# Performance work log

Measured on AMD Instinct MI355X. Metric: run time of the kernel, lower is better.

The kernel has to match this reference:

```python
"""One inference step (DEPTH layers) of a hybrid causal decoder: parallel head groups
(Conformer convolution group + RWKV-7 time-mix group) sharing one combined input projection
and one output projection, then cross-attention into 256 memory tokens, then a gated
ConvFFN; every sub-layer is sandwich RMS-normalised.

Inputs
  x_prompt      (BATCH, SEQ, D_MODEL)          new sequences, positions 0..SEQ-1
  x_sample      (DEC_BATCH, DEC_SEQ, D_MODEL)  new tokens at positions PAST_LEN..PAST_LEN+DEC_SEQ-1
  cache_mem_k   (DEPTH, DEC_BATCH, N_MEM, XA_HEADS, XA_HEAD_DIM)  memory keys (contiguous)
  cache_mem_v   (DEPTH, DEC_BATCH, N_MEM, XA_HEADS, XA_HEAD_DIM)  memory values (contiguous)
  state_conv    (DEPTH, DEC_BATCH, CONV_WIDTH-1, C_CONV)          last 30 GLU outputs (conv group)
  state_shift   (DEPTH, DEC_BATCH, N_RWKV_COLS)                   previous token's projected RWKV columns
  state_wkv     (DEPTH, DEC_BATCH, RWKV_HEADS, RWKV_HEAD_DIM, RWKV_HEAD_DIM)  RWKV-7 matrix state [value, key]
  state_ffn     (DEPTH, DEC_BATCH, FFN_CONV_WIDTH-1, 2*D_FF)      last 2 up-projected FFN rows
  mem_prompt    (BATCH, N_MEM, D_MODEL)        memory tokens of the prompt requests
  then per-layer weights with a leading DEPTH axis.

Output tuple
  (y_prompt (BATCH,SEQ,D_MODEL), y_sample (DEC_BATCH,DEC_SEQ,D_MODEL),
   new_conv_prompt (DEPTH,BATCH,CONV_WIDTH-1,C_CONV), new_conv_sample (DEPTH,DEC_BATCH,CONV_WIDTH-1,C_CONV),
   new_shift_prompt (DEPTH,BATCH,N_RWKV_COLS), new_shift_sample (DEPTH,DEC_BATCH,N_RWKV_COLS),
   new_wkv_prompt (DEPTH,BATCH,H,N,N), new_wkv_sample (DEPTH,DEC_BATCH,H,N,N),
   new_ffn_prompt (DEPTH,BATCH,FFN_CONV_WIDTH-1,2*D_FF), new_ffn_sample (DEPTH,DEC_BATCH,FFN_CONV_WIDTH-1,2*D_FF),
   new_mem_k_prompt (DEPTH,BATCH,N_MEM,XA_HEADS,XA_HEAD_DIM), new_mem_v_prompt (same))
"""
import jax, jax.numpy as jnp
from jax import lax

D_MODEL = 2048
BATCH = 4
SEQ = 2048
DEPTH = 1
DEC_BATCH = 128
DEC_SEQ = 8

MIX_WIDTH = D_MODEL
C_CONV = MIX_WIDTH // 2
CONV_WIDTH = 31
RWKV_HEAD_DIM = 64
RWKV_WIDTH = MIX_WIDTH - C_CONV
RWKV_HEADS = RWKV_WIDTH // RWKV_HEAD_DIM
DECAY_LORA = 96
A_LORA = 96
GATE_LORA = 256
N_RWKV_COLS = 3 * RWKV_WIDTH + DECAY_LORA + A_LORA + GATE_LORA
N_IN_COLS = 2 * C_CONV + N_RWKV_COLS
N_MEM = 256
XA_HEADS = 4
XA_HEAD_DIM = D_MODEL // XA_HEADS
D_FF = 11 * D_MODEL // 4
FFN_CONV_WIDTH = 3
RMS_EPS = 1e-6
LN_EPS = 1e-5
GN_EPS = 64e-5


def rms_norm(x, g):
    xf = x.astype(jnp.float32)
    y = xf * lax.rsqrt(jnp.mean(xf * xf, axis=-1, keepdims=True) + RMS_EPS)
    return (y * g.astype(jnp.float32)).astype(x.dtype)


def layer_norm(x, g, b):
    xf = x.astype(jnp.float32)
    mu = jnp.mean(xf, axis=-1, keepdims=True)
    var = jnp.mean(jnp.square(xf - mu), axis=-1, keepdims=True)
    y = (xf - mu) * lax.rsqrt(var + LN_EPS) * g.astype(jnp.float32) + b.astype(jnp.float32)
    return y.astype(x.dtype)


def causal_dwconv(u, past, w, bias):
    k = w.shape[0]
    t = u.shape[1]
    full = jnp.concatenate([past.astype(u.dtype), u], axis=1)
    wf = w.astype(jnp.float32)
    acc = bias.astype(jnp.float32)
    for j in range(k):
        acc = acc + full[:, j:j + t].astype(jnp.float32) * wf[j]
    return acc.astype(u.dtype), full[:, t:]


def wkv_step(S, inp):
    r, w, k, v, a, b = inp
    sa = jnp.einsum('bhij,bhj->bhi', S, a)
    S = S * w[:, :, None, :] + sa[..., None] * b[:, :, None, :] + v[..., None] * k[:, :, None, :]
    y = jnp.einsum('bhij,bhj->bhi', S, r)
    return S, y


def rwkv7_mix(xs, wkv, p):
    f32 = jnp.float32
    b_, t_ = xs.shape[:2]
    W = RWKV_WIDTH
    heads = lambda z: z.reshape(b_, t_, RWKV_HEADS, RWKV_HEAD_DIM)
    r = xs[..., :W].astype(f32)
    k = xs[..., W:2 * W].astype(f32)
    v = xs[..., 2 * W:3 * W].astype(f32)
    o = 3 * W
    wd = xs[..., o:o + DECAY_LORA]
    ad = xs[..., o + DECAY_LORA:o + DECAY_LORA + A_LORA]
    gd = xs[..., o + DECAY_LORA + A_LORA:]
    w_log = -jax.nn.softplus(-(p['w0'] + jnp.tanh(wd) @ p['w_lora']).astype(f32)) - 0.5
    decay = jnp.exp(-jnp.exp(w_log))
    a = jax.nn.sigmoid((p['a0'] + ad @ p['a_lora']).astype(f32))
    g = (jax.nn.sigmoid(gd) @ p['g_lora']).astype(f32)
    kk = heads(k * p['k_k'].astype(f32))
    kk = kk / jnp.maximum(jnp.sqrt(jnp.sum(kk * kk, axis=-1, keepdims=True)), 1e-12)
    k = k * (1.0 + (a - 1.0) * p['k_a'].astype(f32))
    rh, kh, vh, ah = heads(r), heads(k), heads(v), heads(a)
    seq = tuple(jnp.moveaxis(z, 1, 0) for z in (rh, heads(decay), kh, vh, -kk, kk * ah))
    S_new, ys = lax.scan(wkv_step, wkv.astype(f32), seq)
    y = jnp.moveaxis(ys, 0, 1)
    mu = jnp.mean(y, axis=-1, keepdims=True)
    var = jnp.mean(jnp.square(y - mu), axis=-1, keepdims=True)
    yn = ((y - mu) * lax.rsqrt(var + GN_EPS)).reshape(b_, t_, W)
    yn = yn * p['ln_x_g'].astype(f32) + p['ln_x_b'].astype(f32)
    bonus = jnp.sum(rh * kh * heads(jnp.broadcast_to(p['r_k'].astype(f32), r.shape)), axis=-1, keepdims=True) * vh
    out = (yn + bonus.reshape(b_, t_, W)) * g
    return out.astype(xs.dtype), S_new


def memory_kv(mem, p):
    b_ = mem.shape[0]
    m = rms_norm(mem, p['norm_mem'])
    k = (m @ p['w_k']).reshape(b_, N_MEM, XA_HEADS, XA_HEAD_DIM)
    v = (m @ p['w_v']).reshape(b_, N_MEM, XA_HEADS, XA_HEAD_DIM)
    return k, v


def trunk_layer(x, mem_k, mem_v, conv_buf, shift, wkv, ffn_buf, p):
    b_, t_ = x.shape[:2]
    h = rms_norm(x, p['norm_mix_pre'])
    proj = h @ p['w_in']
    glu = proj[..., :C_CONV] * jax.nn.sigmoid(proj[..., C_CONV:2 * C_CONV])
    cv, new_conv = causal_dwconv(glu, conv_buf, p['conv_dw'], p['conv_dw_b'])
    cv = jax.nn.silu(layer_norm(cv, p['conv_ln_g'], p['conv_ln_b']))
    pr = proj[..., 2 * C_CONV:]
    prev = jnp.concatenate([shift[:, None].astype(pr.dtype), pr[:, :-1]], axis=1)
    xs = pr + (prev - pr) * p['rwkv_mu']
    new_shift = pr[:, -1]
    rw, new_wkv = rwkv7_mix(xs, wkv, p)
    mix = jnp.concatenate([cv, rw.astype(cv.dtype)], axis=-1) @ p['w_out']
    x = x + rms_norm(mix, p['norm_mix_post'])
    h = rms_norm(x, p['norm_xa_pre'])
    q = (h @ p['w_q']).reshape(b_, t_, XA_HEADS, XA_HEAD_DIM)
    s = jnp.einsum('bthd,bmhd->bhtm', q, mem_k.astype(q.dtype)).astype(jnp.float32) * (XA_HEAD_DIM ** -0.5)
    attn = jax.nn.softmax(s, axis=-1).astype(x.dtype)
    o = jnp.einsum('bhtm,bmhd->bthd', attn, mem_v.astype(x.dtype)).reshape(b_, t_, XA_HEADS * XA_HEAD_DIM)
    x = x + rms_norm(o @ p['w_o'], p['norm_xa_post'])
    h = rms_norm(x, p['norm_ffn_pre'])
    up = h @ p['w_up']
    uc, new_ffn = causal_dwconv(up, ffn_buf, p['ffn_dw'], p['ffn_dw_b'])
    act = jax.nn.silu(uc[..., :D_FF]) * uc[..., D_FF:]
    x = x + rms_norm(act @ p['w_down'], p['norm_ffn_post'])
    return x, new_conv, new_shift, new_wkv, new_ffn


def setup_inputs(seed: int = 0) -> dict:
    key = jax.random.key(seed)
    ks = iter(jax.random.split(key, 64))
    nrm = lambda shape, s=1.0: jax.random.normal(next(ks), shape, jnp.float32) * s
    gain = lambda n: 1.0 + nrm((DEPTH, n), 0.05)
    L = DEPTH
    return {
        'x_prompt': nrm((BATCH, SEQ, D_MODEL)),
        'x_sample': nrm((DEC_BATCH, DEC_SEQ, D_MODEL)),
        'cache_mem_k': nrm((L, DEC_BATCH, N_MEM, XA_HEADS, XA_HEAD_DIM)),
        'cache_mem_v': nrm((L, DEC_BATCH, N_MEM, XA_HEADS, XA_HEAD_DIM)),
        'state_conv': nrm((L, DEC_BATCH, CONV_WIDTH - 1, C_CONV), 0.5),
        'state_shift': nrm((L, DEC_BATCH, N_RWKV_COLS)),
        'state_wkv': nrm((L, DEC_BATCH, RWKV_HEADS, RWKV_HEAD_DIM, RWKV_HEAD_DIM), 0.1),
        'state_ffn': nrm((L, DEC_BATCH, FFN_CONV_WIDTH - 1, 2 * D_FF)),
        'mem_prompt': nrm((BATCH, N_MEM, D_MODEL)),
        'norm_mix_pre': gain(D_MODEL),
        'w_in': nrm((L, D_MODEL, N_IN_COLS), D_MODEL ** -0.5),
        'conv_dw': nrm((L, CONV_WIDTH, C_CONV), CONV_WIDTH ** -0.5),
        'conv_dw_b': nrm((L, C_CONV), 0.02),
        'conv_ln_g': gain(C_CONV),
        'conv_ln_b': nrm((L, C_CONV), 0.02),
        'rwkv_mu': jax.random.uniform(next(ks), (L, N_RWKV_COLS), jnp.float32),
        'w0': jax.random.uniform(next(ks), (L, RWKV_WIDTH), jnp.float32, -6.0, 1.0),
        'w_lora': nrm((L, DECAY_LORA, RWKV_WIDTH), 0.1 * DECAY_LORA ** -0.5),
        'a0': nrm((L, RWKV_WIDTH), 0.1),
        'a_lora': nrm((L, A_LORA, RWKV_WIDTH), 0.1 * A_LORA ** -0.5),
        'g_lora': nrm((L, GATE_LORA, RWKV_WIDTH), GATE_LORA ** -0.5),
        'k_k': 0.85 + nrm((L, RWKV_WIDTH), 0.05),
        'k_a': 1.0 + nrm((L, RWKV_WIDTH), 0.05),
        'r_k': nrm((L, RWKV_WIDTH), 0.1),
        'ln_x_g': gain(RWKV_WIDTH),
        'ln_x_b': nrm((L, RWKV_WIDTH), 0.02),
        'w_out': nrm((L, MIX_WIDTH, D_MODEL), MIX_WIDTH ** -0.5),
        'norm_mix_post': gain(D_MODEL),
        'norm_xa_pre': gain(D_MODEL),
        'norm_mem': gain(D_MODEL),
        'w_q': nrm((L, D_MODEL, XA_HEADS * XA_HEAD_DIM), D_MODEL ** -0.5),
        'w_k': nrm((L, D_MODEL, XA_HEADS * XA_HEAD_DIM), D_MODEL ** -0.5),
        'w_v': nrm((L, D_MODEL, XA_HEADS * XA_HEAD_DIM), D_MODEL ** -0.5),
        'w_o': nrm((L, XA_HEADS * XA_HEAD_DIM, D_MODEL), (XA_HEADS * XA_HEAD_DIM) ** -0.5),
        'norm_xa_post': gain(D_MODEL),
        'norm_ffn_pre': gain(D_MODEL),
        'w_up': nrm((L, D_MODEL, 2 * D_FF), D_MODEL ** -0.5),
        'ffn_dw': nrm((L, FFN_CONV_WIDTH, 2 * D_FF), FFN_CONV_WIDTH ** -0.5),
        'ffn_dw_b': nrm((L, 2 * D_FF), 0.02),
        'w_down': nrm((L, D_FF, D_MODEL), D_FF ** -0.5),
        'norm_ffn_post': gain(D_MODEL),
    }


def reference(x_prompt, x_sample, cache_mem_k, cache_mem_v, state_conv, state_shift, state_wkv, state_ffn,
              mem_prompt, norm_mix_pre, w_in, conv_dw, conv_dw_b, conv_ln_g, conv_ln_b, rwkv_mu, w0, w_lora,
              a0, a_lora, g_lora, k_k, k_a, r_k, ln_x_g, ln_x_b, w_out, norm_mix_post, norm_xa_pre, norm_mem,
              w_q, w_k, w_v, w_o, norm_xa_post, norm_ffn_pre, w_up, ffn_dw, ffn_dw_b, w_down, norm_ffn_post):
    bp = x_prompt.shape[0]
    dt = x_prompt.dtype
    yp, ys = x_prompt, x_sample
    conv_p, conv_s, shift_p, shift_s, wkv_p, wkv_s, ffn_p, ffn_s, memk_p, memv_p = ([] for _ in range(10))
    for l in range(DEPTH):
        p = {'norm_mix_pre': norm_mix_pre[l], 'w_in': w_in[l], 'conv_dw': conv_dw[l], 'conv_dw_b': conv_dw_b[l],
             'conv_ln_g': conv_ln_g[l], 'conv_ln_b': conv_ln_b[l], 'rwkv_mu': rwkv_mu[l], 'w0': w0[l],
             'w_lora': w_lora[l], 'a0': a0[l], 'a_lora': a_lora[l], 'g_lora': g_lora[l], 'k_k': k_k[l],
             'k_a': k_a[l], 'r_k': r_k[l], 'ln_x_g': ln_x_g[l], 'ln_x_b': ln_x_b[l], 'w_out': w_out[l],
             'norm_mix_post': norm_mix_post[l], 'norm_xa_pre': norm_xa_pre[l], 'norm_mem': norm_mem[l],
             'w_q': w_q[l], 'w_k': w_k[l], 'w_v': w_v[l], 'w_o': w_o[l], 'norm_xa_post': norm_xa_post[l],
             'norm_ffn_pre': norm_ffn_pre[l], 'w_up': w_up[l], 'ffn_dw': ffn_dw[l], 'ffn_dw_b': ffn_dw_b[l],
             'w_down': w_down[l], 'norm_ffn_post': norm_ffn_post[l]}
        mk, mv = memory_kv(mem_prompt, p)
        yp, c1, s1, w1, f1 = trunk_layer(
            yp, mk, mv,
            jnp.zeros((bp, CONV_WIDTH - 1, C_CONV), dt),
            jnp.zeros((bp, N_RWKV_COLS), dt),
            jnp.zeros((bp, RWKV_HEADS, RWKV_HEAD_DIM, RWKV_HEAD_DIM), jnp.float32),
            jnp.zeros((bp, FFN_CONV_WIDTH - 1, 2 * D_FF), dt), p)
        ys, c2, s2, w2, f2 = trunk_layer(ys, cache_mem_k[l], cache_mem_v[l], state_conv[l], state_shift[l],
                                         state_wkv[l], state_ffn[l], p)
        conv_p.append(c1); conv_s.append(c2); shift_p.append(s1); shift_s.append(s2)
        wkv_p.append(w1); wkv_s.append(w2); ffn_p.append(f1); ffn_s.append(f2)
        memk_p.append(mk); memv_p.append(mv)
    return (yp, ys, jnp.stack(conv_p), jnp.stack(conv_s), jnp.stack(shift_p), jnp.stack(shift_s),
            jnp.stack(wkv_p), jnp.stack(wkv_s), jnp.stack(ffn_p), jnp.stack(ffn_s),
            jnp.stack(memk_p), jnp.stack(memv_p))
```

## Files before the change

### kernel.hip

```cpp
#include <hip/hip_runtime.h>
#include <hip/hip_cooperative_groups.h>
#include <cstdio>
#include <cstdint>
namespace cg = cooperative_groups;
constexpr int D = 2048, MP = 8192, MS = 1024, M = MP + MS, SEQ = 2048, TS = 8, NBP = 4, NBS = 128;
constexpr int CC = 1024, CW = 31, RW = 1024, RH = 16, HD = 64;
constexpr int NRC = 3520, NRCP = 3584, NINP = 5632;
constexpr int NMEM = 256, XH = 4, XD = 512, DFF = 5632, DFF2 = 11264;
namespace pg8 {
#define PG8_LAS __attribute__((address_space(3)))
typedef unsigned short bf16_t;
typedef short bf16x8 __attribute__((ext_vector_type(8)));
typedef float f32x4 __attribute__((ext_vector_type(4)));
typedef unsigned u32x4 __attribute__((ext_vector_type(4)));
constexpr int BM = 256, BK = 64, HALF = 128, HTB = HALF * BK * 2  , STAGE_BYTES = 8 * HTB, NXCD = 8, WGM = 8;

__host__ __device__ __forceinline__ int lds_byte(int r, int c) { const int st = (r >> 4) * 2 + (c >> 5), rr = r & 15, cc = c & 31, ob = rr * 64 + cc * 2; return st * 1024 + (ob ^ (((ob >> 9) & 1) << 5)); }
__host__ __device__ __forceinline__ void stage_rc(int b, int& R, int& C) { const int st = b / 1024, sb = b % 1024, swz = sb ^ (((sb >> 9) & 1) << 5); R = (st >> 1) * 16 + swz / 64; C = (st & 1) * 32 + (swz % 64) / 2; }
__host__ __device__ __forceinline__ int perm32(int rho) { const int n = rho >> 4, i = rho & 15; return 8 * (i >> 2) + 4 * n + (i & 3); }

struct Unit { int pm, pn, ks; };
struct Gemm { const bf16_t* A; const bf16_t* Bt; int M, N, K, ld; };

struct StaticOrder {
    int nM, nN, nwg, G, c;
    __host__ __device__ void init(int M, int N, int G_, int c_) { nM = M / BM; nN = N / BM; nwg = nM * nN; G = G_; c = c_; }
    __host__ __device__ bool next(int i, Unit& u) const {
        const long L = (long)i * G + c; if (L >= nwg) return false;
        int wgid = (int)L; { const int q = nwg / NXCD, r = nwg % NXCD, xcd = wgid % NXCD, off = wgid / NXCD; wgid = (xcd < r ? xcd * (q + 1) : r * (q + 1) + (xcd - r) * q) + off; }
        const int nig = WGM * nN, gid = wgid / nig, fm = gid * WGM, gsz = (nM - fm) < WGM ? (nM - fm) : WGM;
        u.pm = fm + ((wgid % nig) % gsz); u.pn = (wgid % nig) / gsz; u.ks = 0; return true;
    }
    __device__ __forceinline__ void a_ready(const Unit&) const {}
    __device__ __forceinline__ void done(const Unit&) const {}
};

struct SplitOrder {
    int nN, nsplit, nitems, G, c;
    __host__ __device__ void init(int M, int N, int nsplit_, int G_, int c_) { nN = N / BM; nsplit = nsplit_; nitems = (M / BM) * nN * nsplit_; G = G_; c = c_; }
    __host__ __device__ bool next(int i, Unit& u) const { const int L = i * G + c; if (L >= nitems) return false; u.ks = L % nsplit; const int t = L / nsplit; u.pn = t % nN; u.pm = t / nN; return true; }
    __device__ __forceinline__ void a_ready(const Unit&) const {}
    __device__ __forceinline__ void done(const Unit&) const {}
};
__device__ __forceinline__ unsigned cvt_pk_bf16(float lo, float hi) { unsigned r; asm volatile("v_cvt_pk_bf16_f32 %0, %1, %2" : "=v"(r) : "v"(lo), "v"(hi)); return r; }
typedef float f32x2 __attribute__((ext_vector_type(2)));
typedef unsigned u32x2 __attribute__((ext_vector_type(2)));
struct EpiIn {
    static constexpr bool PERM = true, AFTER_DRAIN = false;
    bf16_t* glu; bf16_t* pr; float* oconv_p; float* oconv_s; float* oshift_p; float* oshift_s;
    __device__ __forceinline__ void operator()(const f32x4 (&acc)[2][2][4][2], const Unit& u, int wr, int wc, int fr, int fq) const {
        const int row0 = u.pm * BM + wr * 64 + fr;
        if (u.pn < 8) {
#pragma unroll
            for (int ai = 0; ai < 2; ++ai)
#pragma unroll
                for (int m = 0; m < 4; ++m) {
                    const int row = row0 + ai * HALF + m * 16;
                    float* cdst = nullptr;
                    if (row < MP) { const int t = row & (SEQ - 1); if (t >= SEQ - 30) cdst = oconv_p + (size_t)((row >> 11) * 30 + (t - (SEQ - 30))) * CC; }
                    else { const int rs = row - MP; cdst = oconv_s + (size_t)((rs >> 3) * 30 + 22 + (rs & 7)) * CC; }
#pragma unroll
                    for (int bj = 0; bj < 2; ++bj) {
                        const int cgl = 16 * (8 * u.pn + 4 * bj + wc) + 4 * fq;
                        const f32x4 a = acc[ai][bj][m][0], g = acc[ai][bj][m][1];
                        f32x4 v;
#pragma unroll
                        for (int e = 0; e < 4; ++e) v[e] = a[e] / (1.0f + __expf(-g[e]));
                        u32x2 w; w.x = cvt_pk_bf16(v[0], v[1]); w.y = cvt_pk_bf16(v[2], v[3]);
                        *(u32x2*)(glu + (size_t)row * CC + cgl) = w;
                        if (cdst) *(f32x4*)(cdst + cgl) = v;
                    }
                }
        } else {
#pragma unroll
            for (int ai = 0; ai < 2; ++ai)
#pragma unroll
                for (int m = 0; m < 4; ++m) {
                    const int row = row0 + ai * HALF + m * 16;
                    float* sdst = nullptr;
                    if (row < MP) { if ((row & (SEQ - 1)) == SEQ - 1) sdst = oshift_p + (size_t)(row >> 11) * NRC; }
                    else { const int rs = row - MP; if ((rs & 7) == 7) sdst = oshift_s + (size_t)(rs >> 3) * NRC; }
#pragma unroll
                    for (int bj = 0; bj < 2; ++bj) {
                        const int jj0 = 256 * (u.pn - 8) + 128 * bj + 32 * wc + 8 * fq;
                        const f32x4 v0 = acc[ai][bj][m][0], v1 = acc[ai][bj][m][1];
                        u32x4 w; w.x = cvt_pk_bf16(v0[0], v0[1]); w.y = cvt_pk_bf16(v0[2], v0[3]); w.z = cvt_pk_bf16(v1[0], v1[1]); w.w = cvt_pk_bf16(v1[2], v1[3]);
                        *(u32x4*)(pr + (size_t)row * NRCP + jj0) = w;
                        if (sdst && jj0 < NRC) { *(f32x4*)(sdst + jj0) = v0; *(f32x4*)(sdst + jj0 + 4) = v1; }
                    }
                }
        }
    }
};
struct EpiKV {
    static constexpr bool PERM = false, AFTER_DRAIN = false;
    float* ok; float* ov; bf16_t* kb; bf16_t* vt;
    __device__ __forceinline__ void operator()(const f32x4 (&acc)[2][2][4][2], const Unit& u, int wr, int wc, int fr, int fq) const {
        const int row0 = u.pm * BM + wr * 64 + fr;
#pragma unroll
        for (int ai = 0; ai < 2; ++ai)
#pragma unroll
            for (int m = 0; m < 4; ++m) {
                const int r = row0 + ai * HALF + m * 16;
#pragma unroll
                for (int bj = 0; bj < 2; ++bj)
#pragma unroll
                    for (int n = 0; n < 2; ++n) {
                        const int c = 256 * u.pn + 128 * bj + 32 * wc + 16 * n + 4 * fq;
                        const f32x4 v = acc[ai][bj][m][n];
                        if (u.pn < 8) {
                            *(f32x4*)(ok + (size_t)r * 2048 + c) = v;
                            u32x2 w; w.x = cvt_pk_bf16(v[0], v[1]); w.y = cvt_pk_bf16(v[2], v[3]);
                            *(u32x2*)(kb + (size_t)r * 2048 + c) = w;
                        } else {
                            const int cv = c - 2048;
                            *(f32x4*)(ov + (size_t)r * 2048 + cv) = v;
                            const int b = r >> 8, key = r & 255, h = cv >> 9, d = cv & 511;
                            bf16_t* dst = vt + ((size_t)((b * 4 + h) * 512 + d)) * 256 + key;
                            const unsigned w0 = cvt_pk_bf16(v[0], v[1]), w1 = cvt_pk_bf16(v[2], v[3]);
                            dst[0] = (bf16_t)(w0 & 0xffffu); dst[256] = (bf16_t)(w0 >> 16); dst[512] = (bf16_t)(w1 & 0xffffu); dst[768] = (bf16_t)(w1 >> 16);
                        }
                    }
            }
    }
};
struct EpiF32 {
    static constexpr bool PERM = false, AFTER_DRAIN = false;
    float* C; int ldc; size_t slab;
    __device__ __forceinline__ void operator()(const f32x4 (&acc)[2][2][4][2], const Unit& u, int wr, int wc, int fr, int fq) const {
        const int row0 = u.pm * BM + wr * 64 + fr, col0 = u.pn * BM + wc * 32 + 4 * fq;
#pragma unroll
        for (int ai = 0; ai < 2; ++ai)
#pragma unroll
            for (int m = 0; m < 4; ++m) { float* rowp = C + (size_t)u.ks * slab + (size_t)(row0 + ai * HALF + m * 16) * ldc + col0;
#pragma unroll
                for (int bj = 0; bj < 2; ++bj)
#pragma unroll
                    for (int n = 0; n < 2; ++n) *(f32x4*)(rowp + bj * HALF + n * 16) = acc[ai][bj][m][n]; }
    }
};
struct EpiBf16S {
    static constexpr bool PERM = true, AFTER_DRAIN = false;
    bf16_t* O; int ldc; float scale; float* f;
    __device__ __forceinline__ void operator()(const f32x4 (&acc)[2][2][4][2], const Unit& u, int wr, int wc, int fr, int fq) const {
        const int row0 = u.pm * BM + wr * 64 + fr, col0 = u.pn * BM + wc * 32 + 8 * fq;
#pragma unroll
        for (int ai = 0; ai < 2; ++ai)
#pragma unroll
            for (int m = 0; m < 4; ++m) {
                const int row = row0 + ai * HALF + m * 16;
                long foff = -1;
                if (f) {
                    if (row < MP) { const int t = row & (SEQ - 1); if (t >= SEQ - 2) foff = (long)((row >> 11) * 2 + (t - (SEQ - 2))) * DFF2; }
                    else { const int rs = row - MP, t = rs & 7; if (t >= 6) foff = (long)(NBP * 2 + (rs >> 3) * 2 + (t - 6)) * DFF2; }
                }
                float* fdst = f + (foff < 0 ? 0 : foff);
                bf16_t* rowp = O + (size_t)row * ldc + col0;
#pragma unroll
                for (int bj = 0; bj < 2; ++bj) {
                    const f32x4 v0 = acc[ai][bj][m][0] * scale, v1 = acc[ai][bj][m][1] * scale;
                    u32x4 w; w.x = cvt_pk_bf16(v0[0], v0[1]); w.y = cvt_pk_bf16(v0[2], v0[3]); w.z = cvt_pk_bf16(v1[0], v1[1]); w.w = cvt_pk_bf16(v1[2], v1[3]);
                    *(u32x4*)(rowp + bj * HALF) = w;
                    if (foff >= 0) { *(f32x4*)(fdst + col0 + bj * HALF) = v0; *(f32x4*)(fdst + col0 + bj * HALF + 4) = v1; }
                }
            }
    }
};

template <class Epi, class Sched, bool ALIGN_EPI = false, bool SP2 = false>
__device__ __forceinline__ void gemm_phase(PG8_LAS unsigned char* lds, const Gemm g, const Sched& S, const Epi& E) {
    int tid_ = threadIdx.x; asm volatile("" : "+v"(tid_));
    const int tid = tid_, wid = __builtin_amdgcn_readfirstlane(tid >> 6), lane = tid & 63, wr = wid >> 2, wc = wid & 3, fr = lane & 15, fq = lane >> 4;
    const int K = g.K, nt = K / BK;
    unsigned voffA[2], voffB[2];
#pragma unroll
    for (int i = 0; i < 2; ++i) { int R, C; stage_rc(tid * 16 + i * 8192, R, C); const int Rb = Epi::PERM ? ((R & ~31) + perm32(R & 31)) : R;
        voffA[i] = (unsigned)(R * g.ld + C) * 2u; voffB[i] = (unsigned)(Rb * g.ld + C) * 2u; }
    const size_t kstep = (size_t)(BK * 2);
    const size_t hstep = (size_t)HALF * g.ld * 2;
    const size_t tstep = 2 * hstep;
    const unsigned ldsw = (unsigned)wid * 1024u;
    const int aoff = lds_byte(wr * 64 + fr, fq * 8), boff = lds_byte(wc * 32 + fr, fq * 8);
#define PG8_SA(b, h) (((b) * 2 + (h)) * HTB)
#define PG8_SB(b, h) ((4 + (b) * 2 + (h)) * HTB)
#define PG8_STAGE(bufoff, gbase, voff) do { _Pragma("unroll") for (int _i = 0; _i < 2; ++_i) \
        __builtin_amdgcn_global_load_lds((const unsigned*)((const char*)(gbase) + (voff)[_i]), (PG8_LAS unsigned*)(lds + (bufoff) + ldsw + _i * 8192), 16, 0, 0); } while (0)
#define PG8_LDA(dst, b, h) do { _Pragma("unroll") for (int m = 0; m < 4; ++m) _Pragma("unroll") for (int k = 0; k < 2; ++k) dst[m][k] = *(const PG8_LAS bf16x8*)(lds + PG8_SA(b, h) + aoff + m * 2048 + k * 1024); } while (0)
#define PG8_LDB(dst, b, h) do { _Pragma("unroll") for (int n = 0; n < 2; ++n) _Pragma("unroll") for (int k = 0; k < 2; ++k) dst[n][k] = *(const PG8_LAS bf16x8*)(lds + PG8_SB(b, h) + boff + n * 2048 + k * 1024); } while (0)
#define PG8_MMA(ai, bj, At, Bt) do { __builtin_amdgcn_s_setprio(1); _Pragma("unroll") for (int m = 0; m < 4; ++m) _Pragma("unroll") for (int n = 0; n < 2; ++n) _Pragma("unroll") for (int k = 0; k < 2; ++k) \
        acc[ai][bj][m][n] = __builtin_amdgcn_mfma_f32_16x16x32_bf16(Bt[n][k], At[m][k], acc[ai][bj][m][n], 0, 0, 0); __builtin_amdgcn_s_setprio(0); } while (0)
#define PG8_WAIT_V(n) asm volatile("s_waitcnt vmcnt(" #n ")" ::: "memory")
#define PG8_WAIT_L(n) asm volatile("s_waitcnt lgkmcnt(" #n ")" ::: "memory")
#define PG8_BAR __builtin_amdgcn_s_barrier()
#define PG8_SCHED __builtin_amdgcn_sched_barrier(0)
    Unit cur, nxt; int ui = 0;
    if (!S.next(0, cur)) return;
    f32x4 acc[2][2][4][2];
#pragma unroll
    for (int a = 0; a < 2; ++a)
#pragma unroll
        for (int b = 0; b < 2; ++b)
#pragma unroll
            for (int m = 0; m < 4; ++m)
#pragma unroll
                for (int n = 0; n < 2; ++n) acc[a][b][m][n] = (f32x4){0.f, 0.f, 0.f, 0.f};
    bf16x8 At[4][2], B0[2][2], B1[2][2];
    const size_t sstep = (size_t)K * 2;
    const char* cA = (const char*)g.A + (size_t)cur.pm * tstep + (size_t)cur.ks * sstep; const char* cB = (const char*)g.Bt + (size_t)cur.pn * tstep + (size_t)cur.ks * sstep;
    S.a_ready(cur);
    if constexpr (SP2) {
        PG8_STAGE(PG8_SB(0, 0), cB, voffB); PG8_STAGE(PG8_SB(0, 1), cB + hstep, voffB); PG8_STAGE(PG8_SA(0, 0), cA, voffA); PG8_STAGE(PG8_SA(0, 1), cA + hstep, voffA);
        if (wr == 1) PG8_BAR;
        PG8_WAIT_V(2); PG8_BAR;
        PG8_STAGE(PG8_SB(1, 0), cB + kstep, voffB); PG8_STAGE(PG8_SA(1, 0), cA + kstep, voffA); PG8_STAGE(PG8_SB(1, 1), cB + hstep + kstep, voffB);
        PG8_WAIT_V(6); PG8_BAR;
    } else {
        PG8_STAGE(PG8_SB(0, 0), cB, voffB); PG8_STAGE(PG8_SA(0, 0), cA, voffA); PG8_STAGE(PG8_SB(0, 1), cB + hstep, voffB); PG8_STAGE(PG8_SA(0, 1), cA + hstep, voffA);
        if (wr == 1) PG8_BAR;
        PG8_WAIT_V(4); PG8_BAR;
        PG8_STAGE(PG8_SB(1, 0), cB + kstep, voffB); PG8_STAGE(PG8_SA(1, 0), cA + kstep, voffA); PG8_STAGE(PG8_SB(1, 1), cB + hstep + kstep, voffB);
        PG8_WAIT_V(6); PG8_BAR;
    }
    for (;;) {
        const bool has_next = S.next(ui + 1, nxt);
        const char* nA = has_next ? (const char*)g.A + (size_t)nxt.pm * tstep + (size_t)nxt.ks * sstep : cA; const char* nB = has_next ? (const char*)g.Bt + (size_t)nxt.pn * tstep + (size_t)nxt.ks * sstep : cB;
        for (int t = 0; t < nt; t += 2) {
            const bool last = (t == nt - 2);
            const char* a1 = cA + (size_t)(t + 1) * kstep;
            const char* a2 = last ? nA : cA + (size_t)(t + 2) * kstep; const char* b2 = last ? nB : cB + (size_t)(t + 2) * kstep;
            const char* a3 = a2 + kstep; const char* b3 = b2 + kstep;
            if (last && has_next) S.a_ready(nxt);
            if constexpr (SP2) {
            PG8_LDB(B0, 0, 0); PG8_LDB(B1, 0, 1); PG8_SCHED; PG8_LDA(At, 0, 0); PG8_STAGE(PG8_SA(1, 1), a1 + hstep, voffA);
            PG8_WAIT_V(8); PG8_WAIT_L(0); PG8_BAR; PG8_MMA(0, 0, At, B0); PG8_MMA(0, 1, At, B1); PG8_BAR; PG8_SCHED;
            PG8_LDA(At, 0, 1); PG8_STAGE(PG8_SB(0, 0), b2, voffB); PG8_STAGE(PG8_SB(0, 1), b2 + hstep, voffB); PG8_STAGE(PG8_SA(0, 0), a2, voffA);
            PG8_WAIT_V(8); PG8_WAIT_L(0); PG8_BAR; PG8_MMA(1, 0, At, B0); PG8_MMA(1, 1, At, B1); PG8_BAR; PG8_SCHED;
            PG8_LDB(B0, 1, 0); PG8_LDB(B1, 1, 1); PG8_SCHED; PG8_LDA(At, 1, 0); PG8_STAGE(PG8_SA(0, 1), a2 + hstep, voffA);
            PG8_WAIT_V(8); PG8_WAIT_L(0); PG8_BAR; PG8_MMA(0, 0, At, B0); PG8_MMA(0, 1, At, B1); PG8_BAR; PG8_SCHED;
            PG8_LDA(At, 1, 1); PG8_STAGE(PG8_SB(1, 0), b3, voffB); PG8_STAGE(PG8_SB(1, 1), b3 + hstep, voffB); PG8_STAGE(PG8_SA(1, 0), a3, voffA);
            PG8_WAIT_V(8); PG8_WAIT_L(0); PG8_BAR; PG8_MMA(1, 0, At, B0); PG8_MMA(1, 1, At, B1); PG8_BAR; PG8_SCHED;
            } else {
            PG8_LDB(B0, 0, 0); PG8_SCHED; PG8_LDA(At, 0, 0); PG8_STAGE(PG8_SA(1, 1), a1 + hstep, voffA);
            PG8_WAIT_L(8); PG8_BAR; PG8_WAIT_L(0); PG8_MMA(0, 0, At, B0); PG8_BAR; PG8_SCHED;
            PG8_LDB(B1, 0, 1); PG8_STAGE(PG8_SB(0, 0), b2, voffB);
            PG8_BAR; PG8_WAIT_L(0); PG8_MMA(0, 1, At, B1); PG8_BAR;
            PG8_LDA(At, 0, 1); PG8_STAGE(PG8_SA(0, 0), a2, voffA);
            PG8_BAR; PG8_WAIT_L(0); PG8_MMA(1, 0, At, B0); PG8_BAR; PG8_SCHED;
            PG8_STAGE(PG8_SB(0, 1), b2 + hstep, voffB);
            PG8_WAIT_V(6); PG8_BAR; PG8_MMA(1, 1, At, B1); PG8_BAR;
            PG8_LDB(B0, 1, 0); PG8_SCHED; PG8_LDA(At, 1, 0); PG8_STAGE(PG8_SA(0, 1), a2 + hstep, voffA);
            PG8_WAIT_L(8); PG8_BAR; PG8_WAIT_L(0); PG8_MMA(0, 0, At, B0); PG8_BAR; PG8_SCHED;
            PG8_LDB(B1, 1, 1); PG8_STAGE(PG8_SB(1, 0), b3, voffB);
            PG8_BAR; PG8_WAIT_L(0); PG8_MMA(0, 1, At, B1); PG8_BAR;
            PG8_LDA(At, 1, 1); PG8_STAGE(PG8_SA(1, 0), a3, voffA);
            PG8_BAR; PG8_WAIT_L(0); PG8_MMA(1, 0, At, B0); PG8_BAR; PG8_SCHED;
            PG8_STAGE(PG8_SB(1, 1), b3 + hstep, voffB);
            PG8_WAIT_V(6); PG8_BAR; PG8_MMA(1, 1, At, B1); PG8_BAR;
            }
        }
        if constexpr (ALIGN_EPI) { if (wr == 0) PG8_BAR; }
        if constexpr (!Epi::AFTER_DRAIN) { E(acc, cur, wr, wc, fr, fq); S.done(cur); }
        if (!has_next) break;
#pragma unroll
        for (int a = 0; a < 2; ++a)
#pragma unroll
            for (int b = 0; b < 2; ++b)
#pragma unroll
                for (int m = 0; m < 4; ++m)
#pragma unroll
                    for (int n = 0; n < 2; ++n) acc[a][b][m][n] = (f32x4){0.f, 0.f, 0.f, 0.f};
        cur = nxt; cA = nA; cB = nB; ++ui;
        if constexpr (ALIGN_EPI) { if (wr == 1) PG8_BAR; }
    }
    PG8_WAIT_V(0);
    if constexpr (!ALIGN_EPI) { if (wr == 0) PG8_BAR; }
    PG8_BAR;
    if constexpr (Epi::AFTER_DRAIN) { E.fused(acc, cur, wr, wc, fr, fq, lds, wid, lane); S.done(cur); }
#undef PG8_SA
#undef PG8_SB
#undef PG8_STAGE
#undef PG8_LDA
#undef PG8_LDB
#undef PG8_MMA
#undef PG8_WAIT_V
#undef PG8_WAIT_L
#undef PG8_BAR
#undef PG8_SCHED
}
}
#ifndef PG8_SP2
#define PG8_SP2 true
#endif
#ifndef PG8_ALIGN
#define PG8_ALIGN true
#endif
#define LAS __attribute__((address_space(3)))
typedef unsigned short bf16;
typedef unsigned v4u __attribute__((ext_vector_type(4)));
typedef unsigned v2u __attribute__((ext_vector_type(2)));
typedef float f32x4 __attribute__((ext_vector_type(4)));
typedef float f32x2 __attribute__((ext_vector_type(2)));
typedef short bf16x8 __attribute__((ext_vector_type(8)));
constexpr int NT = 512;
constexpr int LDS_BYTES = 147456;
constexpr int NPHASE = 15;

constexpr size_t MiB = 1u << 20;
constexpr size_t WS_WIN = 1 * MiB, WS_WKV = 23 * MiB, WS_WOUT = 39 * MiB, WS_WQ = 47 * MiB, WS_WO = 55 * MiB, WS_WUP = 63 * MiB, WS_WDN = 107 * MiB;
constexpr size_t WS_LW = 129 * MiB, WS_LA = 129 * MiB + 256 * 1024, WS_LG = 129 * MiB + 512 * 1024;
constexpr size_t WS_HB = 130 * MiB, WS_MB = 166 * MiB, WS_A2 = 170 * MiB, WS_MIX = 206 * MiB, WS_X1 = 278 * MiB, WS_Q = 350 * MiB, WS_O = 386 * MiB;
constexpr size_t WS_KB = 422 * MiB, WS_VT = 426 * MiB, WS_Y = 430 * MiB, WS_G = 466 * MiB, WS_BON = 502 * MiB;
constexpr size_t WS_SHB = 818 * MiB;
constexpr size_t WS_SI = 503 * MiB, SB_STRIDE = 18 * MiB;
constexpr size_t WS_SW = WS_SI + 5 * SB_STRIDE;
constexpr size_t WS_UP = 503 * MiB;
constexpr size_t WS_GLU = 719 * MiB, WS_PR = 737 * MiB;
constexpr size_t WS_ACT = 719 * MiB;
constexpr size_t WS_HIMG = 820 * MiB;
constexpr size_t WS_SLAB = 822 * MiB, SLAB_F = (size_t)MS * D;
constexpr size_t WS_END = 886 * MiB;
constexpr size_t O_YP = 0, O_YS = 16777216, O_CP = 18874368, O_CS = 18997248, O_SP = 22929408, O_SS = 22943488, O_WP = 23394048, O_WS = 23656192,
                 O_FP = 32044800, O_FS = 32134912, O_MK = 35018496, O_MV = 37115648, O_END = 39212800;

enum { I_XP = 0, I_XS, I_CK, I_CV, I_SCONV, I_SSHIFT, I_SWKV, I_SFFN, I_MEM, I_NMIXPRE, I_WIN, I_CDW, I_CDWB, I_CLNG, I_CLNB, I_MU, I_W0, I_WLORA, I_A0, I_ALORA,
       I_GLORA, I_KK, I_KA, I_RK, I_LNXG, I_LNXB, I_WOUT, I_NMIXPOST, I_NXAPRE, I_NMEM, I_WQ, I_WK, I_WV, I_WO, I_NXAPOST, I_NFFNPRE, I_WUP, I_FDW, I_FDWB, I_WDOWN,
       I_NFFNPOST, N_IN };

struct Params { const float* in[N_IN]; float* out; unsigned char* ws; int ph_lo, ph_hi; };

__device__ __forceinline__ unsigned f2bf(float f) { unsigned u = __builtin_bit_cast(unsigned, f); return (u + 0x7fffu + ((u >> 16) & 1u)) >> 16; }
__device__ __forceinline__ unsigned pk2(float lo, float hi) { return f2bf(lo) | (f2bf(hi) << 16); }
__device__ __forceinline__ float bflo(unsigned u) { return __builtin_bit_cast(float, u << 16); }
__device__ __forceinline__ float bfhi(unsigned u) { return __builtin_bit_cast(float, u & 0xffff0000u); }
__device__ __forceinline__ float wave_sum(float v) {
#pragma unroll
    for (int o = 1; o < 64; o <<= 1) v += __shfl_xor(v, o);
    return v;
}
__device__ __forceinline__ float wave_max(float v) {
#pragma unroll
    for (int o = 1; o < 64; o <<= 1) v = fmaxf(v, __shfl_xor(v, o));
    return v;
}
__device__ __forceinline__ float sigm(float x) { return 1.0f / (1.0f + __expf(-x)); }
#define LDS_WAIT() asm volatile("s_waitcnt lgkmcnt(0)" ::: "memory")

typedef __attribute__((address_space(1))) unsigned gu32;
#define XB_TMO      128
#define XB_XCNT(j)  (256  + 64 * (j))
#define XB_XSUB(j)  (1280 + 64 * (j))
#define XB_XGEN(j)  (2304 + 64 * (j))
#define XB_TOP      3328
#define XB_TOPGEN   3392
#define XCD_BAR_WORDS 3456
#define XB_SPIN_CAP (1u << 18)

__device__ __forceinline__ unsigned xb_ld(unsigned* p)              { return __hip_atomic_load(p, __ATOMIC_RELAXED, __HIP_MEMORY_SCOPE_AGENT); }
__device__ __forceinline__ unsigned xb_add(unsigned* p, unsigned v) { return __hip_atomic_fetch_add(p, v, __ATOMIC_RELAXED, __HIP_MEMORY_SCOPE_AGENT); }
__device__ __forceinline__ unsigned xb_xcc_id() { return (unsigned)__builtin_amdgcn_s_getreg((3 << 11) | 20) & 0xFu; }
#define XB_SPIN(cond, bar) do { unsigned _sp = 0; while (cond) { __builtin_amdgcn_s_sleep(1); \
    if ((++_sp & 255u) == 0u) { if (xb_ld(&(bar)[XB_TMO])) break; if (_sp > XB_SPIN_CAP) { atomicAdd(&(bar)[XB_TMO], 1u); break; } } } } while (0)

struct XcdBarrier {
    unsigned* bar; unsigned x;
    volatile LAS unsigned* st;
};

__device__ __forceinline__ XcdBarrier xcd_barrier_post(unsigned* bar, volatile LAS unsigned* st) {
    XcdBarrier b; b.bar = bar; b.x = xb_xcc_id(); b.st = st;
    if (threadIdx.x == 0) (void)xb_add(&bar[XB_XCNT(b.x)], 1u);
    return b;
}
__device__ __forceinline__ void xcd_barrier_complete(unsigned* bar, unsigned x, unsigned& nloc, unsigned& nx) {
    const unsigned G = gridDim.x * gridDim.y * gridDim.z;
    unsigned sum, cnt, mine, sp = 0u;
    for (;;) {
        sum = 0u; cnt = 0u; mine = 0u;
#pragma unroll
        for (unsigned j = 0; j < 16; ++j) { const unsigned c = xb_ld(&bar[XB_XCNT(j)]); sum += c; cnt += (c > 0u) ? 1u : 0u; mine = (j == x) ? c : mine; }
        if (sum == G) break;
        __builtin_amdgcn_s_sleep(1);
        if ((++sp & 255u) == 0u) { if (xb_ld(&bar[XB_TMO])) break; if (sp > XB_SPIN_CAP) { atomicAdd(&bar[XB_TMO], 1u); break; } }
    }
    nloc = mine > 0u ? mine : 1u; nx = cnt > 0u ? cnt : 1u;
}

__device__ __forceinline__ void xcd_barrier(const XcdBarrier& b) {
    asm volatile("s_waitcnt vmcnt(0)" ::: "memory");
    __syncthreads();
    if (threadIdx.x == 0) {
        unsigned* bar = b.bar;
        __builtin_amdgcn_s_waitcnt(0);
        unsigned nloc = b.st[0], nx = b.st[1];
        if (nloc == 0u) { xcd_barrier_complete(bar, b.x, nloc, nx); b.st[0] = nloc; b.st[1] = nx; }
        const unsigned old = xb_add(&bar[XB_XSUB(b.x)], 1u);
        const unsigned gen = old / nloc;
        if (old + 1u == (gen + 1u) * nloc) {
            __builtin_amdgcn_fence(__ATOMIC_RELEASE, "agent");
            asm volatile("s_waitcnt vmcnt(0)" ::: "memory");
            const unsigned og = xb_add(&bar[XB_TOP], 1u);
            const unsigned tg = og / nx;
            if (og + 1u == (tg + 1u) * nx) xb_add(&bar[XB_TOPGEN], 1u);
            else XB_SPIN(xb_ld(&bar[XB_TOPGEN]) == tg, bar);
            __builtin_amdgcn_fence(__ATOMIC_ACQUIRE, "agent");
            xb_add(&bar[XB_XGEN(b.x)], 1u);
            asm volatile("s_waitcnt vmcnt(0)" ::: "memory");
        } else {
            XB_SPIN(xb_ld(&bar[XB_XGEN(b.x)]) == gen, bar);
            __builtin_amdgcn_fence(__ATOMIC_ACQUIRE, "agent");
            asm volatile("s_waitcnt vmcnt(0)" ::: "memory");
        }
    }
    __syncthreads();
}

constexpr int MISC_OFF = LDS_BYTES - 64;
struct Ctx { int tid, lane, wave, bid, G, gw, NGW; };
__device__ __forceinline__ unsigned char* wsbase(const Params& P) { const unsigned long long x = (unsigned long long)P.ws; int lo = __builtin_amdgcn_readfirstlane((int)(unsigned)x), hi = __builtin_amdgcn_readfirstlane((int)(unsigned)(x >> 32));
    asm volatile("" : "+s"(lo), "+s"(hi)); return (unsigned char*)(((unsigned long long)(unsigned)hi << 32) | (unsigned)lo); }
__device__ __forceinline__ const float* inp(const Params& P, int i) { int z; asm volatile("s_mov_b32 %0, 0" : "=s"(z)); return P.in[i + z]; }

#ifndef MK_SUBMASK
#define MK_SUBMASK 0
#endif
#define SUBREP(i) for (int sr_ = 0; sr_ < ((((MK_SUBMASK) >> (i)) & 1) ? 2 : 1); ++sr_)
template <class ColMap>
__device__ __forceinline__ void transpose_item(const float* __restrict__ W, int K, int N, bf16* __restrict__ WT, int kb, int jb, int lane, ColMap cm) {
    const int kr = lane >> 4, l16 = lane & 15, k0 = 64 * kb + 16 * kr, j = 64 * jb + 4 * l16;
    const int sc = cm(j);
    f32x4 v[16];
    if (sc >= 0) {
        const float* src = W + (size_t)k0 * N + sc;
#pragma unroll
        for (int q = 0; q < 16; ++q) v[q] = __builtin_nontemporal_load((const f32x4*)(src + (size_t)q * N));
    } else {
#pragma unroll
        for (int q = 0; q < 16; ++q) v[q] = (f32x4){0.f, 0.f, 0.f, 0.f};
    }
#pragma unroll
    for (int e = 0; e < 4; ++e) {
        bf16* dst = WT + (size_t)(j + e) * K + k0;
        v4u o0, o1;
        o0.x = pk2(v[0][e], v[1][e]); o0.y = pk2(v[2][e], v[3][e]); o0.z = pk2(v[4][e], v[5][e]); o0.w = pk2(v[6][e], v[7][e]);
        o1.x = pk2(v[8][e], v[9][e]); o1.y = pk2(v[10][e], v[11][e]); o1.z = pk2(v[12][e], v[13][e]); o1.w = pk2(v[14][e], v[15][e]);
        *(v4u*)dst = o0; *(v4u*)(dst + 8) = o1;
    }
}
struct MapId { __device__ __forceinline__ int operator()(int j) const { return j; } };
struct MapIn {
    __device__ __forceinline__ int operator()(int j) const {
        if (j < 2048) { const int g = j >> 5, q = (j >> 3) & 3, n = (j >> 2) & 1, e = j & 3; return n * 1024 + 16 * g + 4 * q + e; }
        const int jj = j - 2048; return jj < NRC ? 2048 + jj : -1;
    }
};
__device__ __forceinline__ void rms_row_bf16(const float* __restrict__ xrow, const float* __restrict__ g, bf16* __restrict__ orow, int lane) {
    f32x4 v[8]; float s = 0.f;
#pragma unroll
    for (int j = 0; j < 8; ++j) { v[j] = *(const f32x4*)(xrow + 4 * (lane + 64 * j)); s += (v[j][0] * v[j][0] + v[j][1] * v[j][1]) + (v[j][2] * v[j][2] + v[j][3] * v[j][3]); }
    const float r = rsqrtf(wave_sum(s) * (1.0f / 2048.0f) + 1e-6f);
#pragma unroll
    for (int j = 0; j < 8; ++j) { const f32x4 gg = *(const f32x4*)(g + 4 * (lane + 64 * j));
        v2u o; o.x = pk2(v[j][0] * r * gg[0], v[j][1] * r * gg[1]); o.y = pk2(v[j][2] * r * gg[2], v[j][3] * r * gg[3]);
        *(v2u*)(orow + 4 * (lane + 64 * j)) = o; }
}
__device__ __forceinline__ void p0_prologue(const Params& P, const Ctx& C, LAS unsigned char* lds) {
    unsigned char* ws = wsbase(P);
    constexpr int I_IN = 32 * 88, I_SQ = 32 * 32, I_UP = 32 * 176, I_DN = 88 * 32;
    constexpr int NITEMS = I_IN + 5 * I_SQ + I_UP + I_DN;
    SUBREP(6) for (int it = C.gw; it < NITEMS; it += C.NGW) {
        int r = it;
        if (r < I_IN) { transpose_item(inp(P, I_WIN), 2048, 5568, (bf16*)(ws + WS_WIN), r / 88, r % 88, C.lane, MapIn()); continue; } r -= I_IN;
        if (r < I_SQ) { transpose_item(inp(P, I_WK), 2048, 2048, (bf16*)(ws + WS_WKV), r / 32, r % 32, C.lane, MapId()); continue; } r -= I_SQ;
        if (r < I_SQ) { transpose_item(inp(P, I_WV), 2048, 2048, (bf16*)(ws + WS_WKV) + (size_t)2048 * 2048, r / 32, r % 32, C.lane, MapId()); continue; } r -= I_SQ;
        if (r < I_SQ) { transpose_item(inp(P, I_WOUT), 2048, 2048, (bf16*)(ws + WS_WOUT), r / 32, r % 32, C.lane, MapId()); continue; } r -= I_SQ;
        if (r < I_SQ) { transpose_item(inp(P, I_WQ), 2048, 2048, (bf16*)(ws + WS_WQ), r / 32, r % 32, C.lane, MapId()); continue; } r -= I_SQ;
        if (r < I_SQ) { transpose_item(inp(P, I_WO), 2048, 2048, (bf16*)(ws + WS_WO), r / 32, r % 32, C.lane, MapId()); continue; } r -= I_SQ;
        if (r < I_UP) { transpose_item(inp(P, I_WUP), 2048, 11264, (bf16*)(ws + WS_WUP), r / 176, r % 176, C.lane, MapId()); continue; } r -= I_UP;
        transpose_item(inp(P, I_WDOWN), 5632, 2048, (bf16*)(ws + WS_WDN), r / 32, r % 32, C.lane, MapId());
    }
    const int gt = C.bid * NT + C.tid, ngt = C.G * NT;
    {   const float* s_w = inp(P, I_WLORA); const float* s_a = inp(P, I_ALORA); const float* s_g = inp(P, I_GLORA);
        for (int i = gt; i < 1024 * 96; i += ngt) { const int n = i / 96, k = i - n * 96, h = n >> 6, r = n & 63;
            bf16* img = (bf16*)(ws + WS_HIMG + (size_t)h * 65536);
            img[r * 96 + k] = (bf16)f2bf(s_w[k * 1024 + n]); img[6144 + r * 96 + k] = (bf16)f2bf(s_a[k * 1024 + n]); }
        for (int i = gt; i < 1024 * 256; i += ngt) { const int n = i >> 8, k = i & 255, h = n >> 6, r = n & 63;
            bf16* img = (bf16*)(ws + WS_HIMG + (size_t)h * 65536);
            img[12288 + r * 256 + (((k >> 3) ^ (r & 15)) << 3) + (k & 7)] = (bf16)f2bf(s_g[k * 1024 + n]); }
        const float* mu = inp(P, I_MU); const float* kk = inp(P, I_KK); const float* a0 = inp(P, I_A0); const float* w0 = inp(P, I_W0); const float* ka = inp(P, I_KA); const float* rk = inp(P, I_RK);
        for (int i = gt; i < 16 * 512; i += ngt) { const int h = i >> 9, ar = (i >> 6) & 7, j = i & 63;
            const float* bp = ar == 0 ? mu : ar == 1 ? mu + 1024 : ar == 2 ? mu + 2048 : ar == 3 ? kk : ar == 4 ? a0 : ar == 5 ? w0 : ar == 6 ? ka : rk;
            ((float*)(ws + WS_HIMG + (size_t)h * 65536 + 57344))[ar * 64 + j] = bp[h * 64 + j]; }
    }
    SUBREP(7) for (int m = C.gw; m < M + 1024; m += C.NGW) {
        if (m < M) { const float* xr = m < MP ? inp(P, I_XP) + (size_t)m * D : inp(P, I_XS) + (size_t)(m - MP) * D; rms_row_bf16(xr, inp(P, I_NMIXPRE), (bf16*)(ws + WS_HB) + (size_t)m * D, C.lane); }
        else { const int r = m - M; rms_row_bf16(inp(P, I_MEM) + (size_t)r * D, inp(P, I_NMEM), (bf16*)(ws + WS_MB) + (size_t)r * D, C.lane); }
    }
    { bf16* d = (bf16*)(ws + WS_SHB); const float* sp = inp(P, I_SSHIFT);
      for (int i = gt; i < (NBS + 1) * NRCP; i += ngt) { const int b = i / NRCP, c = i - b * NRCP; d[i] = (b < NBS && c < NRC) ? (bf16)f2bf(sp[(size_t)b * NRC + c]) : (bf16)0; } }
    { const f32x4* s = (const f32x4*)inp(P, I_SCONV); f32x4* d = (f32x4*)(P.out + O_CS);
      for (int i = gt; i < NBS * 22 * 256; i += ngt) { const int b = i / (22 * 256), r = i - b * (22 * 256); d[(size_t)b * 30 * 256 + r] = s[(size_t)b * 30 * 256 + 8 * 256 + r]; } }
}

template <int R>
__device__ __forceinline__ void conv_task(const Params& P, const Ctx& C, LAS unsigned char* lds, int grow0  , int t0  , int sb  ) {
    unsigned char* ws = wsbase(P);
    const bf16* glu = (const bf16*)(ws + WS_GLU);
    LAS unsigned* st = (LAS unsigned*)lds;
    LAS float* red = (LAS float*)(lds + 98304);
    constexpr int NR = R + 30;
    const float* sconv = inp(P, I_SCONV); const float* cdw = inp(P, I_CDW);
    for (int p = C.tid; p < NR * 128; p += NT) {
        const int rr = p >> 7, ch = p & 127; const int t = t0 - 30 + rr;
        v4u v = (v4u){0u, 0u, 0u, 0u};
        if (t >= 0) v = *(const v4u*)(glu + (size_t)(grow0 - 30 + rr) * CC + ch * 8);
        else if (sb >= 0) { const float* s = sconv + ((size_t)sb * 30 + rr) * CC + ch * 8;
            const f32x4 a = *(const f32x4*)s, b = *(const f32x4*)(s + 4); v.x = pk2(a[0], a[1]); v.y = pk2(a[2], a[3]); v.z = pk2(b[0], b[1]); v.w = pk2(b[2], b[3]); }
        *(LAS v4u*)(st + rr * 512 + ch * 4) = v;
    }
    const int c = 2 * C.tid;
    f32x2 w[31];
#pragma unroll
    for (int j = 0; j < 31; ++j) w[j] = *(const f32x2*)(cdw + j * CC + c);
    const f32x2 bias = *(const f32x2*)(inp(P, I_CDWB) + c);
    f32x2 acc[R];
#pragma unroll
    for (int r = 0; r < R; ++r) acc[r] = bias;
    __syncthreads();
#pragma unroll
    for (int rr = 0; rr < NR; ++rr) {
        if ((rr & 3) == 0) asm volatile("" ::: "memory");
        const unsigned u = st[rr * 512 + C.tid]; const float x0 = bflo(u), x1 = bfhi(u);
#pragma unroll
        for (int r = 0; r < R; ++r) { const int j = rr - r; if (j >= 0 && j < 31) { acc[r][0] += x0 * w[j][0]; acc[r][1] += x1 * w[j][1]; } }
    }
    float s[R];
#pragma unroll
    for (int r = 0; r < R; ++r) s[r] = wave_sum(acc[r][0] + acc[r][1]);
    if (C.lane == 0) {
#pragma unroll
        for (int r = 0; r < R; ++r) red[C.wave * 16 + r] = s[r]; }
    __syncthreads();
    float mean[R];
#pragma unroll
    for (int r = 0; r < R; ++r) { float t = 0.f;
#pragma unroll
        for (int wv = 0; wv < 8; ++wv) t += red[wv * 16 + r];
        mean[r] = t * (1.0f / 1024.0f); }
    __syncthreads();
#pragma unroll
    for (int r = 0; r < R; ++r) { const float d0 = acc[r][0] - mean[r], d1 = acc[r][1] - mean[r]; acc[r][0] = d0; acc[r][1] = d1; s[r] = wave_sum(d0 * d0 + d1 * d1); }
    if (C.lane == 0) {
#pragma unroll
        for (int r = 0; r < R; ++r) red[C.wave * 16 + r] = s[r]; }
    __syncthreads();
    const f32x2 lg = *(const f32x2*)(inp(P, I_CLNG) + c), lb = *(const f32x2*)(inp(P, I_CLNB) + c);
    bf16* a2 = (bf16*)(ws + WS_A2);
#pragma unroll
    for (int r = 0; r < R; ++r) { float t = 0.f;
#pragma unroll
        for (int wv = 0; wv < 8; ++wv) t += red[wv * 16 + r];
        const float rstd = rsqrtf(t * (1.0f / 1024.0f) + 1e-5f);
        float y0 = acc[r][0] * rstd * lg[0] + lb[0], y1 = acc[r][1] * rstd * lg[1] + lb[1];
        y0 = y0 * sigm(y0); y1 = y1 * sigm(y1);
        *(unsigned*)(a2 + (size_t)(grow0 + r) * D + c) = pk2(y0, y1); }
    __syncthreads();
}

#define XS8(cp_, pp_, mp_, off_, xs_) do { const v4u cu_ = *(const v4u*)((cp_) + (off_)); const v4u pu_ = *(const v4u*)((pp_) + (off_)); \
        const f32x4 m0_ = *(const f32x4*)((mp_) + (off_)), m1_ = *(const f32x4*)((mp_) + (off_) + 4); float c_, p_; \
        c_ = bflo(cu_.x); p_ = bflo(pu_.x); xs_[0] = c_ + (p_ - c_) * m0_[0]; c_ = bfhi(cu_.x); p_ = bfhi(pu_.x); xs_[1] = c_ + (p_ - c_) * m0_[1]; \
        c_ = bflo(cu_.y); p_ = bflo(pu_.y); xs_[2] = c_ + (p_ - c_) * m0_[2]; c_ = bfhi(cu_.y); p_ = bfhi(pu_.y); xs_[3] = c_ + (p_ - c_) * m0_[3]; \
        c_ = bflo(cu_.z); p_ = bflo(pu_.z); xs_[4] = c_ + (p_ - c_) * m1_[0]; c_ = bfhi(cu_.z); p_ = bfhi(pu_.z); xs_[5] = c_ + (p_ - c_) * m1_[1]; \
        c_ = bflo(cu_.w); p_ = bflo(pu_.w); xs_[6] = c_ + (p_ - c_) * m1_[2]; c_ = bfhi(cu_.w); p_ = bfhi(pu_.w); xs_[7] = c_ + (p_ - c_) * m1_[3]; } while (0)
#define XS4(cp_, pp_, mp_, off_, xs_) do { const v2u cu_ = *(const v2u*)((cp_) + (off_)); const v2u pu_ = *(const v2u*)((pp_) + (off_)); const f32x4 m0_ = *(const f32x4*)((mp_) + (off_)); float c_, p_; \
        c_ = bflo(cu_.x); p_ = bflo(pu_.x); xs_[0] = c_ + (p_ - c_) * m0_[0]; c_ = bfhi(cu_.x); p_ = bfhi(pu_.x); xs_[1] = c_ + (p_ - c_) * m0_[1]; \
        c_ = bflo(cu_.y); p_ = bflo(pu_.y); xs_[2] = c_ + (p_ - c_) * m0_[2]; c_ = bfhi(cu_.y); p_ = bfhi(pu_.y); xs_[3] = c_ + (p_ - c_) * m0_[3]; } while (0)
__device__ __forceinline__ bf16x8 pack8(const float (&x)[8]) {
    v4u o; o.x = pk2(x[0], x[1]); o.y = pk2(x[2], x[3]); o.z = pk2(x[4], x[5]); o.w = pk2(x[6], x[7]);
    return __builtin_bit_cast(bf16x8, o);
}
__device__ __forceinline__ float tanh_fast(float x) { return 1.0f - 2.0f / (1.0f + __expf(2.0f * x)); }
constexpr int PBUF = 65536;
__device__ __forceinline__ void mix4(const v2u cu, const v2u pu, const f32x4 m, float (&xs)[4]) {
    float c_, p_;
    c_ = bflo(cu.x); p_ = bflo(pu.x); xs[0] = c_ + (p_ - c_) * m[0]; c_ = bfhi(cu.x); p_ = bfhi(pu.x); xs[1] = c_ + (p_ - c_) * m[1];
    c_ = bflo(cu.y); p_ = bflo(pu.y); xs[2] = c_ + (p_ - c_) * m[2]; c_ = bfhi(cu.y); p_ = bfhi(pu.y); xs[3] = c_ + (p_ - c_) * m[3];
}
template <int NH>
__device__ __forceinline__ void prep_task(const Params& P, const Ctx& C, LAS unsigned char* lds, int rowblock, int hbase) {
    const int lane = C.lane, fr = lane & 15, fq = lane >> 4, row = rowblock * 128 + C.wave * 16 + fr;
    unsigned char* ws = wsbase(P);
    const bf16* curp = (const bf16*)(ws + WS_PR) + (size_t)row * NRCP;
    const bf16* prvp = curp - NRCP;
    if (row < MP) { if ((row & (SEQ - 1)) == 0) prvp = (const bf16*)(ws + WS_SHB) + (size_t)NBS * NRCP; }
    else { const int rs = row - MP; if ((rs & 7) == 0) prvp = (const bf16*)(ws + WS_SHB) + (size_t)(rs >> 3) * NRCP; }
    const float* mup = inp(P, I_MU);
    const unsigned char* himg = ws + WS_HIMG;
#define PREP_STAGE(h_, b_) do { int ll = lane; asm volatile("" : "+v"(ll)); _Pragma("unroll") for (int q = 0; q < 8; ++q) { const int i = C.wave + 8 * q; \
        __builtin_amdgcn_global_load_lds((const unsigned*)(himg + (size_t)(h_) * PBUF + i * 1024 + ll * 16), (LAS unsigned*)(lds + (b_) * PBUF + i * 1024), 16, 0, 0); } } while (0)
    PREP_STAGE(hbase, 0);
    const int c00 = hbase * 64 + 4 * fq;
    const bf16* c4 = curp + c00; const bf16* p4 = prvp + c00;
    v2u cu[3][4], pu[3][4];
#pragma unroll
    for (int x = 0; x < 3; ++x)
#pragma unroll
        for (int nt = 0; nt < 4; ++nt) { cu[x][nt] = *(const v2u*)(c4 + 1024 * x + 16 * nt); pu[x][nt] = *(const v2u*)(p4 + 1024 * x + 16 * nt); }
    bf16x8 Aw[3], Aa[3], Ag[8];
    {   const bf16* c8 = curp + 3072 + 8 * fq; const bf16* p8 = prvp + 3072 + 8 * fq; const float* m8 = mup + 3072 + 8 * fq;
#pragma unroll
        for (int s = 0; s < 3; ++s) { float xs[8]; XS8(c8, p8, m8, 32 * s, xs);
#pragma unroll
            for (int e = 0; e < 8; ++e) xs[e] = tanh_fast(xs[e]);
            Aw[s] = pack8(xs); }
#pragma unroll
        for (int s = 0; s < 3; ++s) { float xs[8]; XS8(c8, p8, m8, 96 + 32 * s, xs); Aa[s] = pack8(xs); }
        asm volatile("" ::: "memory");
#pragma unroll
        for (int s = 0; s < 8; ++s) { if (s == 4) asm volatile("" ::: "memory");
            float xs[8]; XS8(c8, p8, m8, 192 + 32 * s, xs);
#pragma unroll
            for (int e = 0; e < 8; ++e) xs[e] = sigm(xs[e]);
            Ag[s] = pack8(xs); }
    }
    asm volatile("s_waitcnt vmcnt(0)" ::: "memory");
    __syncthreads();
    constexpr size_t SS = SB_STRIDE / 2;
    const f32x4 z4 = (f32x4){0.f, 0.f, 0.f, 0.f};
    bf16* sb = (bf16*)(ws + WS_SI) + (size_t)row * RW + c00; float* sw = (float*)(ws + WS_SW) + (size_t)row * RW + c00; bf16* gb = (bf16*)(ws + WS_G) + (size_t)row * RW + c00;
    float* bonp = (float*)(ws + WS_BON) + (size_t)row * RH + hbase;
    const int lwo = fr * 192 + fq * 16, lgo = 24576 + fr * 512, lpo = 57344 + fq * 16;
#pragma unroll 1
    for (int hh = 0; hh < NH; ++hh) {
        if (hh + 1 < NH) PREP_STAGE(hbase + hh + 1, (hh + 1) & 1);
        const LAS unsigned char* wb = lds + (hh & 1) * PBUF;
        float ss = 0.f;
#pragma unroll
        for (int nt = 0; nt < 4; ++nt) {
            float xk0[4]; mix4(cu[1][nt], pu[1][nt], *(const LAS f32x4*)(wb + lpo + 1 * 256 + nt * 64), xk0);
            const f32x4 kkw = *(const LAS f32x4*)(wb + lpo + 3 * 256 + nt * 64);
#pragma unroll
            for (int e = 0; e < 4; ++e) { const float t = xk0[e] * kkw[e]; ss += t * t; }
        }
        ss += __shfl_xor(ss, 16); ss += __shfl_xor(ss, 32);
        const float inv = 1.0f / fmaxf(sqrtf(ss), 1e-12f);
        float bon = 0.f;
#pragma unroll
        for (int nt = 0; nt < 4; ++nt) {
            f32x4 accW = z4, accA = z4, accG = z4;
#pragma unroll
            for (int s = 0; s < 3; ++s) { const bf16x8 bw = *(const LAS bf16x8*)(wb + lwo + nt * 3072 + s * 64), ba = *(const LAS bf16x8*)(wb + 12288 + lwo + nt * 3072 + s * 64);
                accW = __builtin_amdgcn_mfma_f32_16x16x32_bf16(bw, Aw[s], accW, 0, 0, 0); accA = __builtin_amdgcn_mfma_f32_16x16x32_bf16(ba, Aa[s], accA, 0, 0, 0); }
#pragma unroll
            for (int s = 0; s < 8; ++s) { const bf16x8 bg = *(const LAS bf16x8*)(wb + lgo + nt * 8192 + (((4 * s + fq) ^ fr) * 16)); accG = __builtin_amdgcn_mfma_f32_16x16x32_bf16(bg, Ag[s], accG, 0, 0, 0); }
            float xr[4], xv[4], xkk[4];
            mix4(cu[0][nt], pu[0][nt], *(const LAS f32x4*)(wb + lpo + 0 * 256 + nt * 64), xr);
            mix4(cu[1][nt], pu[1][nt], *(const LAS f32x4*)(wb + lpo + 1 * 256 + nt * 64), xkk);
            mix4(cu[2][nt], pu[2][nt], *(const LAS f32x4*)(wb + lpo + 2 * 256 + nt * 64), xv);
            const f32x4 kkw = *(const LAS f32x4*)(wb + lpo + 3 * 256 + nt * 64), a0 = *(const LAS f32x4*)(wb + lpo + 4 * 256 + nt * 64), w0 = *(const LAS f32x4*)(wb + lpo + 5 * 256 + nt * 64);
            const f32x4 ka = *(const LAS f32x4*)(wb + lpo + 6 * 256 + nt * 64), rk = *(const LAS f32x4*)(wb + lpo + 7 * 256 + nt * 64);
            f32x4 vw; float vk[4], va[4], vb[4];
#pragma unroll
            for (int e = 0; e < 4; ++e) {
                const float ee = 0.6065306597126334f * sigm(w0[e] + accW[e]);
                vw[e] = __expf(-ee);
                const float a = sigm(a0[e] + accA[e]);
                const float kn = xkk[e] * kkw[e] * inv;
                const float k2 = xkk[e] * (1.0f + (a - 1.0f) * ka[e]);
                vk[e] = k2; va[e] = -kn; vb[e] = kn * a;
                bon += xr[e] * k2 * rk[e];
            }
            bf16* so = sb + 16 * nt;
            *(v2u*)(so + 0 * SS) = (v2u){pk2(xr[0], xr[1]), pk2(xr[2], xr[3])};
            *(v2u*)(so + 1 * SS) = (v2u){pk2(vk[0], vk[1]), pk2(vk[2], vk[3])};
            *(v2u*)(so + 2 * SS) = (v2u){pk2(xv[0], xv[1]), pk2(xv[2], xv[3])};
            *(v2u*)(so + 3 * SS) = (v2u){pk2(va[0], va[1]), pk2(va[2], va[3])};
            *(v2u*)(so + 4 * SS) = (v2u){pk2(vb[0], vb[1]), pk2(vb[2], vb[3])};
            *(f32x4*)(sw + 16 * nt) = vw;
            *(v2u*)(gb + 16 * nt) = (v2u){pk2(accG[0], accG[1]), pk2(accG[2], accG[3])};
        }
        bon += __shfl_xor(bon, 16); bon += __shfl_xor(bon, 32);
        if (fq == 0) bonp[hh] = bon;
        sb += 64; sw += 64; gb += 64;
        if (hh + 1 < NH) { c4 += 64; p4 += 64;
#pragma unroll
            for (int x = 0; x < 3; ++x)
#pragma unroll
                for (int nt = 0; nt < 4; ++nt) { cu[x][nt] = *(const v2u*)(c4 + 1024 * x + 16 * nt); pu[x][nt] = *(const v2u*)(p4 + 1024 * x + 16 * nt); } }
        asm volatile("s_waitcnt vmcnt(0)" ::: "memory");
        __syncthreads();
    }
#undef PREP_STAGE
}

constexpr int TC = 32, STEPF = 5 * 64 + 16, STEPQ = STEPF / 4, CHUNKQ = TC * STEPQ;
template <int CTRL> __device__ __forceinline__ float dppf(float x) { return __builtin_bit_cast(float, __builtin_amdgcn_update_dpp(0, __builtin_bit_cast(int, x), CTRL, 0xF, 0xF, true)); }
__device__ __forceinline__ float allred16(float x) {
    x += dppf<0xB1>(x);
    x += dppf<0x4E>(x);
    x += dppf<0x141>(x);
    x += dppf<0x140>(x);
    return x;
}
#define SCAN_BAR() do { asm volatile("s_waitcnt lgkmcnt(0)" ::: "memory"); __builtin_amdgcn_s_barrier(); asm volatile("" ::: "memory"); } while (0)
#define SCAN_STEP(S01, S23, r4, w4, k4, a4, b4, v, yout) do { \
        f32x2 p2 = S01 * (f32x2){a4[0], a4[1]}; p2 = S23 * (f32x2){a4[2], a4[3]} + p2; \
        const float sa = allred16(p2[0] + p2[1]); const f32x2 sa2 = (f32x2){sa, sa}, v2 = (f32x2){v, v}; \
        f32x2 t01 = v2 * (f32x2){k4[0], k4[1]}, t23 = v2 * (f32x2){k4[2], k4[3]}; \
        t01 = sa2 * (f32x2){b4[0], b4[1]} + t01; t23 = sa2 * (f32x2){b4[2], b4[3]} + t23; \
        S01 = S01 * (f32x2){w4[0], w4[1]} + t01; S23 = S23 * (f32x2){w4[2], w4[3]} + t23; \
        f32x2 q2 = S01 * (f32x2){r4[0], r4[1]}; q2 = S23 * (f32x2){r4[2], r4[3]} + q2; \
        yout = allred16(q2[0] + q2[1]); } while (0)
__device__ __forceinline__ void scan_prompt(const Params& P, const Ctx& C, LAS unsigned char* lds, int chain, int rb) {
    unsigned char* ws = wsbase(P);
    const int b = chain >> 4, h = chain & 15, m0 = b * SEQ;
    LAS float* buf = (LAS float*)lds;
    constexpr int NCH = SEQ / TC;
    if (C.wave >= 4) {
        const int ht = C.tid - 256;
        const bf16* SB = (const bf16*)(ws + WS_SI); constexpr size_t SBS = SB_STRIDE / 2; const float* SW = (const float*)(ws + WS_SW);
        v4u stg[7];
#define SCAN_HLOAD(ck_) do { int htl = ht; asm volatile("" : "+v"(htl)); _Pragma("unroll") for (int q = 0; q < 7; ++q) { const int ip = htl + q * 256; if (ip < TC * 50) { const int t = ip / 50, p = ip - t * 50; \
            const size_t rowo = (size_t)(m0 + (ck_) * TC + t) * RW + h * 64; const void* src; \
            if (p < 32) { const int g = p >> 3; const int arr = g == 0 ? 0 : g == 1 ? 1 : g == 2 ? 3 : 4; src = SB + arr * SBS + rowo + 8 * (p & 7); } \
            else if (p < 34) src = SB + 2 * SBS + rowo + rb * 16 + 8 * (p - 32); \
            else src = SW + rowo + 4 * (p - 34); \
            stg[q] = *(const v4u*)src; } } } while (0)
#define SCAN_HWRITE(ck_) do { int htl = ht; asm volatile("" : "+v"(htl)); LAS float* dbase = buf + ((ck_) & 1) * (TC * STEPF); _Pragma("unroll") for (int q = 0; q < 7; ++q) { const int ip = htl + q * 256; if (ip < TC * 50) { const int t = ip / 50, p = ip - t * 50; \
            LAS float* d = dbase + t * STEPF; \
            if (p >= 34) *(LAS v4u*)(d + 64 + 4 * (p - 34)) = stg[q]; \
            else { const int g = p >> 3; const int off = p < 32 ? (g == 0 ? 0 : g == 1 ? 128 : g == 2 ? 192 : 256) + 8 * (p & 7) : 320 + 8 * (p - 32); \
                const v4u u = stg[q]; \
                *(LAS v4u*)(d + off) = (v4u){u.x << 16, u.x & 0xffff0000u, u.y << 16, u.y & 0xffff0000u}; \
                *(LAS v4u*)(d + off + 4) = (v4u){u.z << 16, u.z & 0xffff0000u, u.w << 16, u.w & 0xffff0000u}; } } } } while (0)
        SCAN_HLOAD(0); SCAN_HWRITE(0); SCAN_HLOAD(1);
        SCAN_BAR();
        for (int ck = 0; ck < NCH; ++ck) {
            if (ck + 1 < NCH) SCAN_HWRITE(ck + 1);
            if (ck + 2 < NCH) SCAN_HLOAD(ck + 2);
            SCAN_BAR();
        }
#undef SCAN_HLOAD
#undef SCAN_HWRITE
    } else {
        float* Y = (float*)(ws + WS_Y);
        const int rowl = C.lane >> 4, cl = C.lane & 15, irow = rb * 16 + C.wave * 4 + rowl;
        f32x2 S01 = (f32x2){0.f, 0.f}, S23 = (f32x2){0.f, 0.f};
        float yk = 0.f;
        SCAN_BAR();
        for (int ck = 0; ck < NCH; ++ck) {
            const LAS float* cb = buf + (ck & 1) * (TC * STEPF);
            f32x4 r4 = *(const LAS f32x4*)(cb + 0 * 64 + 4 * cl), w4 = *(const LAS f32x4*)(cb + 1 * 64 + 4 * cl), k4 = *(const LAS f32x4*)(cb + 2 * 64 + 4 * cl);
            f32x4 a4 = *(const LAS f32x4*)(cb + 3 * 64 + 4 * cl), b4 = *(const LAS f32x4*)(cb + 4 * 64 + 4 * cl); float v = cb[320 + C.wave * 4 + rowl];
#pragma unroll 4
            for (int t = 0; t < TC; ++t) {
                const LAS float* nb = cb + (t + 1 < TC ? t + 1 : t) * STEPF;
                const f32x4 nr = *(const LAS f32x4*)(nb + 0 * 64 + 4 * cl), nw = *(const LAS f32x4*)(nb + 1 * 64 + 4 * cl), nk = *(const LAS f32x4*)(nb + 2 * 64 + 4 * cl);
                const f32x4 na = *(const LAS f32x4*)(nb + 3 * 64 + 4 * cl), nbb = *(const LAS f32x4*)(nb + 4 * 64 + 4 * cl); const float nv = nb[320 + C.wave * 4 + rowl];
                float y; SCAN_STEP(S01, S23, r4, w4, k4, a4, b4, v, y);
                yk = (cl == (t & 15)) ? y : yk;
                if ((t & 15) == 15) Y[(size_t)(m0 + ck * TC + (t & ~15) + cl) * RW + h * 64 + irow] = yk;
                r4 = nr; w4 = nw; k4 = nk; a4 = na; b4 = nbb; v = nv;
            }
            SCAN_BAR();
        }
        float* so = P.out + O_WP + ((size_t)chain * 64 + irow) * 64 + 4 * cl;
        *(f32x4*)so = (f32x4){S01[0], S01[1], S23[0], S23[1]};
    }
    __syncthreads();
}
__device__ __forceinline__ f32x4 ld_bf4(const bf16* p) { const v2u u = *(const v2u*)p; return (f32x4){bflo(u.x), bfhi(u.x), bflo(u.y), bfhi(u.y)}; }
__device__ __forceinline__ void scan_sample(const Params& P, const Ctx& C, const float* swkv, int chain, int half) {
    unsigned char* ws = wsbase(P);
    const int b = chain >> 4, h = chain & 15, m0 = MP + 8 * b;
    const bf16* ub = (const bf16*)(ws + WS_SI) + (size_t)m0 * RW + h * 64; constexpr size_t SBS = SB_STRIDE / 2;
    const float* uw = (const float*)(ws + WS_SW) + (size_t)m0 * RW + h * 64;
    float* Y = (float*)(ws + WS_Y);
    const int rowl = C.lane >> 4, cl = C.lane & 15, irow = half * 32 + C.wave * 4 + rowl, lo = 4 * cl;
    const f32x4 s4 = *(const f32x4*)(swkv + ((size_t)chain * 64 + irow) * 64 + 4 * cl);
    f32x2 S01 = (f32x2){s4[0], s4[1]}, S23 = (f32x2){s4[2], s4[3]};
    float yk = 0.f;
#pragma unroll 2
    for (int t = 0; t < 8; ++t) {
        const bf16* ut = ub + t * RW;
        const f32x4 r4 = ld_bf4(ut + 0 * SBS + lo), k4 = ld_bf4(ut + 1 * SBS + lo), a4 = ld_bf4(ut + 3 * SBS + lo), b4 = ld_bf4(ut + 4 * SBS + lo);
        const f32x4 w4 = *(const f32x4*)(uw + t * RW + lo); const float v = bflo((unsigned)(ut + 2 * SBS)[irow]);
        float y; SCAN_STEP(S01, S23, r4, w4, k4, a4, b4, v, y);
        yk = (cl == t) ? y : yk;
    }
    if (cl < 8) Y[(size_t)(m0 + cl) * RW + h * 64 + irow] = yk;
    *(f32x4*)(P.out + O_WS + ((size_t)chain * 64 + irow) * 64 + 4 * cl) = (f32x4){S01[0], S01[1], S23[0], S23[1]};
}

__device__ __forceinline__ void post_row(const Params& P, int row, int lane) {
    unsigned char* ws = wsbase(P);
    const float* Y = (const float*)(ws + WS_Y) + (size_t)row * RW + 16 * lane;
    const bf16* V = (const bf16*)(ws + WS_SI) + 2 * (SB_STRIDE / 2) + (size_t)row * RW + 16 * lane;
    const bf16* G = (const bf16*)(ws + WS_G) + (size_t)row * RW + 16 * lane;
    const float bon = ((const float*)(ws + WS_BON))[(size_t)row * RH + (lane >> 2)];
    float y[16], s = 0.f;
#pragma unroll
    for (int q = 0; q < 4; ++q) { const f32x4 t = *(const f32x4*)(Y + 4 * q); y[4 * q] = t[0]; y[4 * q + 1] = t[1]; y[4 * q + 2] = t[2]; y[4 * q + 3] = t[3]; s += (t[0] + t[1]) + (t[2] + t[3]); }
    s += __shfl_xor(s, 1); s += __shfl_xor(s, 2);
    const float mu = s * (1.0f / 64.0f); float q2 = 0.f;
#pragma unroll
    for (int e = 0; e < 16; ++e) { y[e] -= mu; q2 += y[e] * y[e]; }
    q2 += __shfl_xor(q2, 1); q2 += __shfl_xor(q2, 2);
    const float rstd = rsqrtf(q2 * (1.0f / 64.0f) + 64e-5f);
    const float* lg = inp(P, I_LNXG) + 16 * lane; const float* lb = inp(P, I_LNXB) + 16 * lane;
    unsigned o[8];
#pragma unroll
    for (int q = 0; q < 4; ++q) { const f32x4 g4 = *(const f32x4*)(lg + 4 * q), b4 = *(const f32x4*)(lb + 4 * q), v4 = ld_bf4(V + 4 * q), gg = ld_bf4(G + 4 * q);
        float r[4];
#pragma unroll
        for (int e = 0; e < 4; ++e) r[e] = (y[4 * q + e] * rstd * g4[e] + b4[e] + bon * v4[e]) * gg[e];
        o[2 * q] = pk2(r[0], r[1]); o[2 * q + 1] = pk2(r[2], r[3]); }
    bf16* dst = (bf16*)(ws + WS_A2) + (size_t)row * D + 1024 + 16 * lane;
    *(v4u*)dst = (v4u){o[0], o[1], o[2], o[3]}; *(v4u*)(dst + 8) = (v4u){o[4], o[5], o[6], o[7]};
}

__device__ __forceinline__ void rowpass(const float* xa, const float* __restrict__ mix, int nslab, const float* __restrict__ g1, float* xo,
                                        const float* __restrict__ g2, bf16* __restrict__ hb, int lane) {
    f32x4 mv[8]; float s = 0.f;
#pragma unroll
    for (int j = 0; j < 8; ++j) { mv[j] = *(const f32x4*)(mix + 4 * (lane + 64 * j));
        for (int sl = 1; sl < nslab; ++sl) mv[j] += *(const f32x4*)(mix + sl * SLAB_F + 4 * (lane + 64 * j));
        s += (mv[j][0] * mv[j][0] + mv[j][1] * mv[j][1]) + (mv[j][2] * mv[j][2] + mv[j][3] * mv[j][3]); }
    const float r = rsqrtf(wave_sum(s) * (1.0f / 2048.0f) + 1e-6f);
    float s2 = 0.f;
#pragma unroll
    for (int j = 0; j < 8; ++j) { const f32x4 a = *(const f32x4*)(xa + 4 * (lane + 64 * j)), gg = *(const f32x4*)(g1 + 4 * (lane + 64 * j));
        mv[j] = a + mv[j] * r * gg; *(f32x4*)(xo + 4 * (lane + 64 * j)) = mv[j];
        s2 += (mv[j][0] * mv[j][0] + mv[j][1] * mv[j][1]) + (mv[j][2] * mv[j][2] + mv[j][3] * mv[j][3]); }
    if (hb) {
        const float r2 = rsqrtf(wave_sum(s2) * (1.0f / 2048.0f) + 1e-6f);
#pragma unroll
        for (int j = 0; j < 8; ++j) { const f32x4 gg = *(const f32x4*)(g2 + 4 * (lane + 64 * j));
            v2u o; o.x = pk2(mv[j][0] * r2 * gg[0], mv[j][1] * r2 * gg[1]); o.y = pk2(mv[j][2] * r2 * gg[2], mv[j][3] * r2 * gg[3]);
            *(v2u*)(hb + 4 * (lane + 64 * j)) = o; }
    }
}
__device__ __forceinline__ void attn_prompt_task(const Params& P, const Ctx& C, LAS unsigned char* lds, int b, int h, int qt) {
    unsigned char* ws = wsbase(P);
    const bf16* Qg = (const bf16*)(ws + WS_Q); const bf16* Kg = (const bf16*)(ws + WS_KB); const bf16* VTg = (const bf16*)(ws + WS_VT);
    bf16* Og = (bf16*)(ws + WS_O);
    const int fr = C.lane & 15, fq = C.lane >> 4;
    const int qrow = b * SEQ + qt * 128 + C.wave * 16 + fr;
    constexpr int BUFB = 33792;
    bf16x8 Qf[16];
#pragma unroll
    for (int s = 0; s < 16; ++s) Qf[s] = *(const bf16x8*)(Qg + (size_t)qrow * D + h * XD + 32 * s + 8 * fq);
    f32x4 accS[16];
#pragma unroll
    for (int nt = 0; nt < 16; ++nt) accS[nt] = (f32x4){0.f, 0.f, 0.f, 0.f};
    v4u stg[4];
#define ATT_GLOAD(c_) do { if ((c_) < 8) { _Pragma("unroll") for (int i = 0; i < 4; ++i) { const int idx = C.tid + i * NT, key = idx >> 3, ch = idx & 7; \
            stg[i] = *(const v4u*)(Kg + (size_t)(b * NMEM + key) * D + h * XD + (c_) * 64 + ch * 8); } } \
        else { _Pragma("unroll") for (int i = 0; i < 4; ++i) { const int idx = C.tid + i * NT, dd = idx >> 5, ch = idx & 31; \
            stg[i] = *(const v4u*)(VTg + ((size_t)((b * XH + h) * XD + ((c_) - 8) * 64 + dd)) * NMEM + ch * 8); } } } while (0)
#define ATT_SWRITE(c_) do { LAS unsigned char* sbuf = lds + ((c_) & 1) * BUFB; if ((c_) < 8) { _Pragma("unroll") for (int i = 0; i < 4; ++i) { const int idx = C.tid + i * NT, key = idx >> 3, ch = idx & 7; \
            *(LAS v4u*)(sbuf + key * 128 + ((ch ^ (key & 7)) * 16)) = stg[i]; } } \
        else { _Pragma("unroll") for (int i = 0; i < 4; ++i) { const int idx = C.tid + i * NT, dd = idx >> 5, ch = idx & 31; \
            *(LAS v4u*)(sbuf + dd * 528 + ch * 16) = stg[i]; } } } while (0)
    ATT_GLOAD(0); ATT_SWRITE(0); __syncthreads();
    bf16x8 Pf[8];
#pragma unroll
    for (int c = 0; c < 8; ++c) {
        ATT_GLOAD(c + 1);
        const LAS unsigned char* sbuf = lds + (c & 1) * BUFB;
#pragma unroll
        for (int ss = 0; ss < 2; ++ss)
#pragma unroll
            for (int nt = 0; nt < 16; ++nt) {
                const int key = 16 * nt + fr, ch = ss * 4 + fq;
                const bf16x8 kf = *(const LAS bf16x8*)(sbuf + key * 128 + ((ch ^ (key & 7)) * 16));
                accS[nt] = __builtin_amdgcn_mfma_f32_16x16x32_bf16(kf, Qf[2 * c + ss], accS[nt], 0, 0, 0);
            }
        if (c == 7) {
            float mx = -3.0e38f;
#pragma unroll
            for (int nt = 0; nt < 16; ++nt) mx = fmaxf(mx, fmaxf(fmaxf(accS[nt][0], accS[nt][1]), fmaxf(accS[nt][2], accS[nt][3])));
            mx = fmaxf(mx, __shfl_xor(mx, 16)); mx = fmaxf(mx, __shfl_xor(mx, 32));
            float sum = 0.f;
#pragma unroll
            for (int nt = 0; nt < 16; ++nt) {
#pragma unroll
                for (int e = 0; e < 4; ++e) { const float p = exp2f(accS[nt][e] - mx); accS[nt][e] = p; sum += p; } }
            sum += __shfl_xor(sum, 16); sum += __shfl_xor(sum, 32);
            const float inv = 1.0f / sum;
#pragma unroll
            for (int s = 0; s < 8; ++s) { v4u o; o.x = pk2(accS[2 * s][0] * inv, accS[2 * s][1] * inv); o.y = pk2(accS[2 * s][2] * inv, accS[2 * s][3] * inv);
                o.z = pk2(accS[2 * s + 1][0] * inv, accS[2 * s + 1][1] * inv); o.w = pk2(accS[2 * s + 1][2] * inv, accS[2 * s + 1][3] * inv); Pf[s] = __builtin_bit_cast(bf16x8, o); }
        }
        ATT_SWRITE(c + 1);
        __syncthreads();
    }
    for (int c = 8; c < 16; ++c) {
        if (c + 1 < 16) ATT_GLOAD(c + 1);
        const LAS unsigned char* sbuf = lds + (c & 1) * BUFB;
        const int dv = c - 8;
        f32x4 accO[4];
#pragma unroll
        for (int nd = 0; nd < 4; ++nd) accO[nd] = (f32x4){0.f, 0.f, 0.f, 0.f};
#pragma unroll
        for (int s = 0; s < 8; ++s)
#pragma unroll
            for (int nd = 0; nd < 4; ++nd) {
                const LAS unsigned char* rp = sbuf + (nd * 16 + fr) * 528 + (32 * s + 4 * fq) * 2;
                const v2u lo = *(const LAS v2u*)rp, hi = *(const LAS v2u*)(rp + 32);
                const bf16x8 vf = __builtin_bit_cast(bf16x8, ((v4u){lo.x, lo.y, hi.x, hi.y}));
                accO[nd] = __builtin_amdgcn_mfma_f32_16x16x32_bf16(vf, Pf[s], accO[nd], 0, 0, 0);
            }
#pragma unroll
        for (int nd = 0; nd < 4; ++nd) { v2u o; o.x = pk2(accO[nd][0], accO[nd][1]); o.y = pk2(accO[nd][2], accO[nd][3]);
            *(v2u*)(Og + (size_t)qrow * D + h * XD + dv * 64 + nd * 16 + 4 * fq) = o; }
        if (c + 1 < 16) ATT_SWRITE(c + 1);
        __syncthreads();
    }
#undef ATT_GLOAD
#undef ATT_SWRITE
}
__device__ __forceinline__ void attn_sample_task(const Params& P, const Ctx& C, LAS unsigned char* lds, int b, int h) {
    unsigned char* ws = wsbase(P);
    bf16* Og = (bf16*)(ws + WS_O);
    const float* CK = inp(P, I_CK); const float* CV = inp(P, I_CV);
    LAS float* sS = (LAS float*)lds;
    LAS float* sP = (LAS float*)(lds + 8192);
    const int row0 = MP + 8 * b;
    float qv[8][8];
#pragma unroll
    for (int q = 0; q < 8; ++q) { const float* qp = (const float*)(ws + WS_SLAB) + (size_t)(8 * b + q) * D + h * XD;
        f32x4 a = *(const f32x4*)(qp + 4 * C.lane), c2 = *(const f32x4*)(qp + 256 + 4 * C.lane);
        for (int sl = 1; sl < 8; ++sl) { a += *(const f32x4*)(qp + sl * SLAB_F + 4 * C.lane); c2 += *(const f32x4*)(qp + sl * SLAB_F + 256 + 4 * C.lane); }
        a *= 0.06375871479f; c2 *= 0.06375871479f;
        qv[q][0] = a[0]; qv[q][1] = a[1]; qv[q][2] = a[2]; qv[q][3] = a[3]; qv[q][4] = c2[0]; qv[q][5] = c2[1]; qv[q][6] = c2[2]; qv[q][7] = c2[3]; }
    for (int k0 = 0; k0 < 32; k0 += 4) {
        f32x4 ka[4], kb2[4];
#pragma unroll
        for (int u = 0; u < 4; ++u) { const float* kp = CK + ((size_t)(b * NMEM + C.wave * 32 + k0 + u) * XH + h) * XD; ka[u] = *(const f32x4*)(kp + 4 * C.lane); kb2[u] = *(const f32x4*)(kp + 256 + 4 * C.lane); }
#pragma unroll
        for (int u = 0; u < 4; ++u) {
            float part[8];
#pragma unroll
            for (int q = 0; q < 8; ++q) part[q] = (qv[q][0] * ka[u][0] + qv[q][1] * ka[u][1]) + (qv[q][2] * ka[u][2] + qv[q][3] * ka[u][3]) + (qv[q][4] * kb2[u][0] + qv[q][5] * kb2[u][1]) + (qv[q][6] * kb2[u][2] + qv[q][7] * kb2[u][3]);
#pragma unroll
            for (int q = 0; q < 8; ++q) part[q] = wave_sum(part[q]);
            if (C.lane == 0) {
#pragma unroll
                for (int q = 0; q < 8; ++q) sS[q * 256 + C.wave * 32 + k0 + u] = part[q]; }
        }
    }
    __syncthreads();
    {
        const int q = C.wave; const f32x4 s4 = *(const LAS f32x4*)(sS + q * 256 + 4 * C.lane);
        const float mx = wave_max(fmaxf(fmaxf(s4[0], s4[1]), fmaxf(s4[2], s4[3])));
        const float p0 = exp2f(s4[0] - mx), p1 = exp2f(s4[1] - mx), p2 = exp2f(s4[2] - mx), p3 = exp2f(s4[3] - mx);
        const float inv = 1.0f / wave_sum((p0 + p1) + (p2 + p3));
        sP[(4 * C.lane + 0) * 8 + q] = p0 * inv; sP[(4 * C.lane + 1) * 8 + q] = p1 * inv; sP[(4 * C.lane + 2) * 8 + q] = p2 * inv; sP[(4 * C.lane + 3) * 8 + q] = p3 * inv;
    }
    __syncthreads();
    float acc[8];
#pragma unroll
    for (int q = 0; q < 8; ++q) acc[q] = 0.f;
    const int d = C.wave * 64 + C.lane;
    for (int k0 = 0; k0 < 256; k0 += 8) {
        float vv[8];
#pragma unroll
        for (int u = 0; u < 8; ++u) vv[u] = CV[((size_t)(b * NMEM + k0 + u) * XH + h) * XD + d];
#pragma unroll
        for (int u = 0; u < 8; ++u) { const f32x4 pa = *(const LAS f32x4*)(sP + (k0 + u) * 8), pb = *(const LAS f32x4*)(sP + (k0 + u) * 8 + 4);
            acc[0] += pa[0] * vv[u]; acc[1] += pa[1] * vv[u]; acc[2] += pa[2] * vv[u]; acc[3] += pa[3] * vv[u];
            acc[4] += pb[0] * vv[u]; acc[5] += pb[1] * vv[u]; acc[6] += pb[2] * vv[u]; acc[7] += pb[3] * vv[u]; }
    }
#pragma unroll
    for (int q = 0; q < 8; ++q) Og[(size_t)(row0 + q) * D + h * XD + d] = (bf16)f2bf(acc[q]);
    __syncthreads();
}

__device__ __forceinline__ void unpack8(const v4u u, float (&x)[8]) { x[0] = bflo(u.x); x[1] = bfhi(u.x); x[2] = bflo(u.y); x[3] = bfhi(u.y); x[4] = bflo(u.z); x[5] = bfhi(u.z); x[6] = bflo(u.w); x[7] = bfhi(u.w); }
__device__ __forceinline__ void ffn_conv_act(const Params& P, const Ctx& C) {
    unsigned char* ws = wsbase(P);
    const bf16* UP = (const bf16*)(ws + WS_UP); bf16* ACT = (bf16*)(ws + WS_ACT);
    const float* FW = inp(P, I_FDW); const float* FB = inp(P, I_FDWB); const float* SF = inp(P, I_SFFN);
    constexpr int NG = DFF / 8;
    constexpr int NRUN = 256 + 128;
    for (int it = C.bid * NT + C.tid; it < NRUN * NG; it += C.G * NT) {
        const int run = it / NG, c = (it - run * NG) * 8;
        int row0, nrow, sb = -1, t0;
        if (run < 256) { row0 = run * 32; nrow = 32; t0 = row0 & (SEQ - 1); } else { sb = run - 256; row0 = MP + 8 * sb; nrow = 8; t0 = 0; }
        float w[2][3][8], bs[2][8];
#pragma unroll
        for (int hf = 0; hf < 2; ++hf) {
#pragma unroll
            for (int j = 0; j < 3; ++j) { const f32x4 a = *(const f32x4*)(FW + j * DFF2 + hf * DFF + c), b2 = *(const f32x4*)(FW + j * DFF2 + hf * DFF + c + 4);
                w[hf][j][0] = a[0]; w[hf][j][1] = a[1]; w[hf][j][2] = a[2]; w[hf][j][3] = a[3]; w[hf][j][4] = b2[0]; w[hf][j][5] = b2[1]; w[hf][j][6] = b2[2]; w[hf][j][7] = b2[3]; }
            const f32x4 a = *(const f32x4*)(FB + hf * DFF + c), b2 = *(const f32x4*)(FB + hf * DFF + c + 4);
            bs[hf][0] = a[0]; bs[hf][1] = a[1]; bs[hf][2] = a[2]; bs[hf][3] = a[3]; bs[hf][4] = b2[0]; bs[hf][5] = b2[1]; bs[hf][6] = b2[2]; bs[hf][7] = b2[3];
        }
        float xm2[2][8], xm1[2][8];
#pragma unroll
        for (int hf = 0; hf < 2; ++hf) {
            if (sb >= 0) { const float* s = SF + (size_t)sb * 2 * DFF2 + hf * DFF + c;
                const f32x4 a = *(const f32x4*)s, b2 = *(const f32x4*)(s + 4), a1 = *(const f32x4*)(s + DFF2), b1 = *(const f32x4*)(s + DFF2 + 4);
                xm2[hf][0] = a[0]; xm2[hf][1] = a[1]; xm2[hf][2] = a[2]; xm2[hf][3] = a[3]; xm2[hf][4] = b2[0]; xm2[hf][5] = b2[1]; xm2[hf][6] = b2[2]; xm2[hf][7] = b2[3];
                xm1[hf][0] = a1[0]; xm1[hf][1] = a1[1]; xm1[hf][2] = a1[2]; xm1[hf][3] = a1[3]; xm1[hf][4] = b1[0]; xm1[hf][5] = b1[1]; xm1[hf][6] = b1[2]; xm1[hf][7] = b1[3]; }
            else if (t0 > 0) { unpack8(*(const v4u*)(UP + (size_t)(row0 - 2) * DFF2 + hf * DFF + c), xm2[hf]); unpack8(*(const v4u*)(UP + (size_t)(row0 - 1) * DFF2 + hf * DFF + c), xm1[hf]); }
            else {
#pragma unroll
                for (int e = 0; e < 8; ++e) { xm2[hf][e] = 0.f; xm1[hf][e] = 0.f; } }
        }
        for (int r0 = 0; r0 < nrow; r0 += 4) {
            v4u u[4][2];
#pragma unroll
            for (int i = 0; i < 4; ++i) { u[i][0] = *(const v4u*)(UP + (size_t)(row0 + r0 + i) * DFF2 + c); u[i][1] = *(const v4u*)(UP + (size_t)(row0 + r0 + i) * DFF2 + DFF + c); }
#pragma unroll
            for (int i = 0; i < 4; ++i) {
                float x[2][8], uc[2][8];
                unpack8(u[i][0], x[0]); unpack8(u[i][1], x[1]);
#pragma unroll
                for (int hf = 0; hf < 2; ++hf)
#pragma unroll
                    for (int e = 0; e < 8; ++e) { uc[hf][e] = bs[hf][e] + w[hf][0][e] * xm2[hf][e] + w[hf][1][e] * xm1[hf][e] + w[hf][2][e] * x[hf][e]; xm2[hf][e] = xm1[hf][e]; xm1[hf][e] = x[hf][e]; }
                float a[8];
#pragma unroll
                for (int e = 0; e < 8; ++e) a[e] = uc[0][e] * sigm(uc[0][e]) * uc[1][e];
                v4u o; o.x = pk2(a[0], a[1]); o.y = pk2(a[2], a[3]); o.z = pk2(a[4], a[5]); o.w = pk2(a[6], a[7]);
                *(v4u*)(ACT + (size_t)(row0 + r0 + i) * DFF + c) = o;
            }
        }
    }
}

template <bool COOP>
__global__ void __launch_bounds__(NT, 2) mega(Params P) {
    extern __shared__ __attribute__((aligned(16))) unsigned char lds_raw[];
    LAS unsigned char* lds = (LAS unsigned char*)lds_raw;
    Ctx C0; C0.tid = threadIdx.x; C0.lane = C0.tid & 63; C0.wave = __builtin_amdgcn_readfirstlane(C0.tid >> 6); C0.bid = blockIdx.x; C0.G = gridDim.x;
    C0.gw = C0.bid * 8 + C0.wave; C0.NGW = C0.G * 8;
    const int lo = P.ph_lo, hi = P.ph_hi;
    if (threadIdx.x < 4) ((LAS unsigned*)(lds + MISC_OFF))[threadIdx.x] = 0u;
    __syncthreads();
    XcdBarrier xbar; xbar.bar = nullptr; xbar.x = 0; xbar.st = nullptr;
    if constexpr (COOP) xbar = xcd_barrier_post((unsigned*)P.ws, (volatile LAS unsigned*)(lds + MISC_OFF));
#ifndef MK_ONLY
#define MK_ONLY -1
#endif
#define IN(k) ((MK_ONLY < 0 || MK_ONLY == (k)) && lo <= (k) && (k) < hi)
#define PH_CTX() Ctx C = C0; unsigned char* ws = wsbase(P); (void)ws; asm volatile("" : "+v"(C.tid), "+v"(C.lane), "+s"(C.wave), "+s"(C.gw), "+s"(C.bid))
#ifndef MK_REPMASK
#define MK_REPMASK 0
#endif
#define NREP(k) (((MK_REPMASK >> (k)) & 1) ? 2 : 1)
#define SEAM(k) do { if constexpr (COOP) { if (IN(k) && IN((k) + 1)) { if ((k) == 0) cg::this_grid().sync(); else xcd_barrier(xbar); } } } while (0)

    for (int rep_ = 0; rep_ < NREP(0); ++rep_) if (IN(0)) { PH_CTX(); p0_prologue(P, C, lds); __syncthreads(); }
    SEAM(0);
    for (int rep_ = 0; rep_ < NREP(1); ++rep_) if (IN(1)) { PH_CTX();
        { pg8::Gemm g{(const pg8::bf16_t*)(ws + WS_HB), (const pg8::bf16_t*)(ws + WS_WIN), M, NINP, D, D}; pg8::StaticOrder S; S.init(M, NINP, C.G, C.bid);
          pg8::EpiIn E{(pg8::bf16_t*)(ws + WS_GLU), (pg8::bf16_t*)(ws + WS_PR), P.out + O_CP, P.out + O_CS, P.out + O_SP, P.out + O_SS};
          pg8::gemm_phase<pg8::EpiIn, pg8::StaticOrder, PG8_ALIGN, PG8_SP2>(lds, g, S, E); }
        { pg8::Gemm g{(const pg8::bf16_t*)(ws + WS_MB), (const pg8::bf16_t*)(ws + WS_WKV), 1024, 4096, D, D}; pg8::StaticOrder S; S.init(1024, 4096, C.G, (C.bid + C.G - 24) % C.G);
          pg8::EpiKV E{P.out + O_MK, P.out + O_MV, (pg8::bf16_t*)(ws + WS_KB), (pg8::bf16_t*)(ws + WS_VT)};
          pg8::gemm_phase<pg8::EpiKV, pg8::StaticOrder, PG8_ALIGN, PG8_SP2>(lds, g, S, E); }
    }
    SEAM(1);
    for (int rep_ = 0; rep_ < NREP(2); ++rep_) if (IN(2)) { PH_CTX();
        SUBREP(0) for (int tk = C.bid; tk < 640; tk += C.G) {
            if (tk < 512) { const int b = tk >> 7, r0 = (tk & 127) * 16; conv_task<16>(P, C, lds, b * SEQ + r0, r0, -1); }
            else { const int sb = tk - 512; conv_task<8>(P, C, lds, MP + 8 * sb, 0, sb); }
        }
        SUBREP(1) for (int tk = C.bid; tk < 144; tk += C.G) prep_task<8>(P, C, lds, tk >> 1, (tk & 1) * 8);
    }
    SEAM(2);
    for (int rep_ = 0; rep_ < NREP(3); ++rep_) if (IN(3)) { PH_CTX();
        const float* swkv = inp(P, I_SWKV);
        SUBREP(2) for (int tk = C.bid; tk < 256; tk += C.G) scan_prompt(P, C, lds, tk >> 2, tk & 3);
        SUBREP(3) for (int tk = C.bid; tk < 4096; tk += C.G) scan_sample(P, C, swkv, tk >> 1, tk & 1);
    }
    SEAM(3);
    for (int rep_ = 0; rep_ < NREP(4); ++rep_) if (IN(4)) { PH_CTX(); for (int m = C.gw; m < M; m += C.NGW) post_row(P, m, C.lane); }
    SEAM(4);
    for (int rep_ = 0; rep_ < NREP(5); ++rep_) if (IN(5)) { PH_CTX();
        { pg8::Gemm g{(const pg8::bf16_t*)(ws + WS_A2), (const pg8::bf16_t*)(ws + WS_WOUT), MP, D, D, D}; pg8::StaticOrder S; S.init(MP, D, C.G, C.bid);
          pg8::EpiF32 E{(float*)(ws + WS_MIX), D, 0}; pg8::gemm_phase<pg8::EpiF32, pg8::StaticOrder, PG8_ALIGN, PG8_SP2>(lds, g, S, E); }
        { pg8::Gemm g{(const pg8::bf16_t*)(ws + WS_A2) + (size_t)MP * D, (const pg8::bf16_t*)(ws + WS_WOUT), MS, D, D / 8, D}; pg8::SplitOrder S; S.init(MS, D, 8, C.G, C.bid);
          pg8::EpiF32 E{(float*)(ws + WS_SLAB), D, SLAB_F}; pg8::gemm_phase<pg8::EpiF32, pg8::SplitOrder, PG8_ALIGN, PG8_SP2>(lds, g, S, E); } }
    SEAM(5);
    for (int rep_ = 0; rep_ < NREP(6); ++rep_) if (IN(6)) { PH_CTX(); const float* xp = inp(P, I_XP); const float* xs = inp(P, I_XS); const float* g1 = inp(P, I_NMIXPOST); const float* g2 = inp(P, I_NXAPRE);
        for (int m = C.gw; m < M; m += C.NGW) { const float* xr = m < MP ? xp + (size_t)m * D : xs + (size_t)(m - MP) * D;
        const float* mx = m < MP ? (const float*)(ws + WS_MIX) + (size_t)m * D : (const float*)(ws + WS_SLAB) + (size_t)(m - MP) * D;
        rowpass(xr, mx, m < MP ? 1 : 8, g1, (float*)(ws + WS_X1) + (size_t)m * D, g2, (bf16*)(ws + WS_HB) + (size_t)m * D, C.lane); } }
    SEAM(6);
    for (int rep_ = 0; rep_ < NREP(7); ++rep_) if (IN(7)) { PH_CTX();
        { pg8::Gemm g{(const pg8::bf16_t*)(ws + WS_HB), (const pg8::bf16_t*)(ws + WS_WQ), MP, D, D, D}; pg8::StaticOrder S; S.init(MP, D, C.G, C.bid);
          pg8::EpiBf16S E{(pg8::bf16_t*)(ws + WS_Q), D, 0.06375871479f  , nullptr};
          pg8::gemm_phase<pg8::EpiBf16S, pg8::StaticOrder, PG8_ALIGN, PG8_SP2>(lds, g, S, E); }
        { pg8::Gemm g{(const pg8::bf16_t*)(ws + WS_HB) + (size_t)MP * D, (const pg8::bf16_t*)(ws + WS_WQ), MS, D, D / 8, D}; pg8::SplitOrder S; S.init(MS, D, 8, C.G, C.bid);
          pg8::EpiF32 E{(float*)(ws + WS_SLAB), D, SLAB_F}; pg8::gemm_phase<pg8::EpiF32, pg8::SplitOrder, PG8_ALIGN, PG8_SP2>(lds, g, S, E); } }
    SEAM(7);
    for (int rep_ = 0; rep_ < NREP(8); ++rep_) if (IN(8)) { PH_CTX();
        SUBREP(4) for (int tk = C.bid; tk < 256; tk += C.G) attn_prompt_task(P, C, lds, tk >> 6, (tk >> 4) & 3, tk & 15);
        SUBREP(5) for (int tk = C.bid; tk < 512; tk += C.G) attn_sample_task(P, C, lds, tk >> 2, tk & 3);
    }
    SEAM(8);
    for (int rep_ = 0; rep_ < NREP(9); ++rep_) if (IN(9)) { PH_CTX();
        { pg8::Gemm g{(const pg8::bf16_t*)(ws + WS_O), (const pg8::bf16_t*)(ws + WS_WO), MP, D, D, D}; pg8::StaticOrder S; S.init(MP, D, C.G, C.bid);
          pg8::EpiF32 E{(float*)(ws + WS_MIX), D, 0}; pg8::gemm_phase<pg8::EpiF32, pg8::StaticOrder, PG8_ALIGN, PG8_SP2>(lds, g, S, E); }
        { pg8::Gemm g{(const pg8::bf16_t*)(ws + WS_O) + (size_t)MP * D, (const pg8::bf16_t*)(ws + WS_WO), MS, D, D / 8, D}; pg8::SplitOrder S; S.init(MS, D, 8, C.G, C.bid);
          pg8::EpiF32 E{(float*)(ws + WS_SLAB), D, SLAB_F}; pg8::gemm_phase<pg8::EpiF32, pg8::SplitOrder, PG8_ALIGN, PG8_SP2>(lds, g, S, E); } }
    SEAM(9);
    for (int rep_ = 0; rep_ < NREP(10); ++rep_) if (IN(10)) { PH_CTX(); const float* g1 = inp(P, I_NXAPOST); const float* g2 = inp(P, I_NFFNPRE);
        for (int m = C.gw; m < M; m += C.NGW) { float* x1 = (float*)(ws + WS_X1) + (size_t)m * D;
        const float* mx = m < MP ? (const float*)(ws + WS_MIX) + (size_t)m * D : (const float*)(ws + WS_SLAB) + (size_t)(m - MP) * D;
        rowpass(x1, mx, m < MP ? 1 : 8, g1, x1, g2, (bf16*)(ws + WS_HB) + (size_t)m * D, C.lane); } }
    SEAM(10);
    for (int rep_ = 0; rep_ < NREP(11); ++rep_) if (IN(11)) { PH_CTX(); pg8::Gemm g{(const pg8::bf16_t*)(ws + WS_HB), (const pg8::bf16_t*)(ws + WS_WUP), M, DFF2, D, D}; pg8::StaticOrder S; S.init(M, DFF2, C.G, C.bid);
        pg8::EpiBf16S E{(pg8::bf16_t*)(ws + WS_UP), DFF2, 1.0f, P.out + O_FP};
        pg8::gemm_phase<pg8::EpiBf16S, pg8::StaticOrder, PG8_ALIGN, PG8_SP2>(lds, g, S, E); }
    SEAM(11);
    for (int rep_ = 0; rep_ < NREP(12); ++rep_) if (IN(12)) { PH_CTX(); ffn_conv_act(P, C); }
    SEAM(12);
    for (int rep_ = 0; rep_ < NREP(13); ++rep_) if (IN(13)) { PH_CTX();
        { pg8::Gemm g{(const pg8::bf16_t*)(ws + WS_ACT), (const pg8::bf16_t*)(ws + WS_WDN), MP, D, DFF, DFF}; pg8::StaticOrder S; S.init(MP, D, C.G, C.bid);
          pg8::EpiF32 E{(float*)(ws + WS_MIX), D, 0}; pg8::gemm_phase<pg8::EpiF32, pg8::StaticOrder, PG8_ALIGN, PG8_SP2>(lds, g, S, E); }
        { pg8::Gemm g{(const pg8::bf16_t*)(ws + WS_ACT) + (size_t)MP * DFF, (const pg8::bf16_t*)(ws + WS_WDN), MS, D, DFF / 4, DFF}; pg8::SplitOrder S; S.init(MS, D, 4, C.G, (C.bid + 128) % C.G);
          pg8::EpiF32 E{(float*)(ws + WS_SLAB), D, SLAB_F}; pg8::gemm_phase<pg8::EpiF32, pg8::SplitOrder, PG8_ALIGN, PG8_SP2>(lds, g, S, E); } }
    SEAM(13);
    for (int rep_ = 0; rep_ < NREP(14); ++rep_) if (IN(14)) { PH_CTX(); const float* g1 = inp(P, I_NFFNPOST);
        for (int m = C.gw; m < M; m += C.NGW) { const float* x2 = (const float*)(ws + WS_X1) + (size_t)m * D;
        float* yo = m < MP ? P.out + O_YP + (size_t)m * D : P.out + O_YS + (size_t)(m - MP) * D;
        const float* mx = m < MP ? (const float*)(ws + WS_MIX) + (size_t)m * D : (const float*)(ws + WS_SLAB) + (size_t)(m - MP) * D;
        rowpass(x2, mx, m < MP ? 1 : 4, g1, yo, nullptr, nullptr, C.lane); } }
#undef IN
#undef SEAM
}

#ifndef MK_ONE_LAUNCH
#define MK_ONE_LAUNCH 1
#endif
extern "C" void kernel_launch(void* const* d_in, const int* in_sizes, int n_in, void* d_out, int out_size, void* d_ws, size_t ws_size, hipStream_t stream) {
    static int grid = 0;
    if (grid == 0) {
        if (n_in != N_IN || (size_t)out_size != O_END || ws_size < WS_END) { fprintf(stderr, "kernel_launch: unexpected sizes: n_in %d out %d ws %zu (need %zu)\n", n_in, out_size, ws_size, (size_t)WS_END); grid = -1; return; }
        int dev = 0, cus = 0, per_cu = 0;
        (void)hipGetDevice(&dev); (void)hipDeviceGetAttribute(&cus, hipDeviceAttributeMultiprocessorCount, dev);
        (void)hipFuncSetAttribute((const void*)mega<(MK_ONE_LAUNCH != 0)>, hipFuncAttributeMaxDynamicSharedMemorySize, LDS_BYTES);
        (void)hipOccupancyMaxActiveBlocksPerMultiprocessor(&per_cu, (const void*)mega<(MK_ONE_LAUNCH != 0)>, NT, LDS_BYTES);
        fprintf(stderr, "kernel_launch: cus %d, occupancy query %d block(s)/CU, ws %zu MiB\n", cus, per_cu, ws_size >> 20);
        (void)hipGetLastError();
        grid = cus;
        if (per_cu < 1) { fprintf(stderr, "kernel_launch: occupancy query says 0 blocks per CU\n"); }
    }
    if (grid < 0) return;
    if (hipMemsetAsync(d_ws, 0, 16384, stream) != hipSuccess) { fprintf(stderr, "kernel_launch: hipMemsetAsync failed\n"); return; }
    Params p{};
    for (int i = 0; i < N_IN; ++i) p.in[i] = (const float*)d_in[i];
    p.out = (float*)d_out; p.ws = (unsigned char*)d_ws;
#if MK_ONE_LAUNCH
    p.ph_lo = 0; p.ph_hi = NPHASE;
    void* args[] = {&p};
    hipError_t e = hipLaunchCooperativeKernel((const void*)mega<true>, dim3(grid), dim3(NT), args, LDS_BYTES, stream);
    if (e != hipSuccess) fprintf(stderr, "cooperative launch failed: %s (grid %d)\n", hipGetErrorString(e), grid);
#else
    for (int ph = 0; ph < NPHASE; ++ph) { p.ph_lo = ph; p.ph_hi = ph + 1; hipLaunchKernelGGL((mega<false>), dim3(grid), dim3(NT), LDS_BYTES, stream, p); }
#endif
}
```

Baseline: 2.177 ms.

## Overlap deferred weight transposes with prompt scan and restructure prep/scan work split

Moves most weight-transpose work out of the prologue and runs it on the helper waves of the prompt WKV scan, with an extra cleanup loop afterwards for any leftover items. The prep task is split so the gate-LoRA MFMA pass runs in its own staged loop. The scan helper now precomputes the a·b and k·a dot products and the w·a product, replacing the per-step inner product in the scan. Conv and prep tasks get a dedicated block split when the grid has 256 blocks, and the sample scan unroll is raised. This hides transpose bandwidth behind a latency-bound serial scan and shortens the scan's inner loop, at the cost of more registers and more complex scheduling that depends on grid size.

```diff
diff --git a/kernel.hip b/kernel.hip
--- a/kernel.hip
+++ b/kernel.hip
@@ -425,10 +425,9 @@
 #endif
 #define SUBREP(i) for (int sr_ = 0; sr_ < ((((MK_SUBMASK) >> (i)) & 1) ? 2 : 1); ++sr_)
 template <class ColMap>
-__device__ __forceinline__ void transpose_item(const float* __restrict__ W, int K, int N, bf16* __restrict__ WT, int kb, int jb, int lane, ColMap cm) {
+__device__ __forceinline__ void transpose_load(const float* __restrict__ W, int N, int kb, int jb, int lane, ColMap cm, f32x4 (&v)[16]) {
     const int kr = lane >> 4, l16 = lane & 15, k0 = 64 * kb + 16 * kr, j = 64 * jb + 4 * l16;
     const int sc = cm(j);
-    f32x4 v[16];
     if (sc >= 0) {
         const float* src = W + (size_t)k0 * N + sc;
 #pragma unroll
@@ -437,6 +436,9 @@
 #pragma unroll
         for (int q = 0; q < 16; ++q) v[q] = (f32x4){0.f, 0.f, 0.f, 0.f};
     }
+}
+__device__ __forceinline__ void transpose_store(int K, bf16* __restrict__ WT, int kb, int jb, int lane, const f32x4 (&v)[16]) {
+    const int kr = lane >> 4, l16 = lane & 15, k0 = 64 * kb + 16 * kr, j = 64 * jb + 4 * l16;
 #pragma unroll
     for (int e = 0; e < 4; ++e) {
         bf16* dst = WT + (size_t)(j + e) * K + k0;
@@ -446,6 +448,10 @@
         *(v4u*)dst = o0; *(v4u*)(dst + 8) = o1;
     }
 }
+template <class ColMap>
+__device__ __forceinline__ void transpose_item(const float* __restrict__ W, int K, int N, bf16* __restrict__ WT, int kb, int jb, int lane, ColMap cm) {
+    f32x4 v[16]; transpose_load(W, N, kb, jb, lane, cm, v); transpose_store(K, WT, kb, jb, lane, v);
+}
 struct MapId { __device__ __forceinline__ int operator()(int j) const { return j; } };
 struct MapIn {
     __device__ __forceinline__ int operator()(int j) const {
@@ -463,20 +469,25 @@
         v2u o; o.x = pk2(v[j][0] * r * gg[0], v[j][1] * r * gg[1]); o.y = pk2(v[j][2] * r * gg[2], v[j][3] * r * gg[3]);
         *(v2u*)(orow + 4 * (lane + 64 * j)) = o; }
 }
+constexpr int I_SQ_ = 32 * 32, I_UP_ = 32 * 176, I_DN_ = 88 * 32, NDEF = 3 * I_SQ_ + I_UP_ + I_DN_;
+struct DefItem { const float* W; bf16* WT; int K, N, kb, jb; };
+__device__ __forceinline__ DefItem def_item(const Params& P, unsigned char* ws, int r) {
+    DefItem d;
+    if (r < I_SQ_) { d.W = inp(P, I_WOUT); d.WT = (bf16*)(ws + WS_WOUT); d.K = 2048; d.N = 2048; d.kb = r / 32; d.jb = r % 32; return d; } r -= I_SQ_;
+    if (r < I_SQ_) { d.W = inp(P, I_WQ); d.WT = (bf16*)(ws + WS_WQ); d.K = 2048; d.N = 2048; d.kb = r / 32; d.jb = r % 32; return d; } r -= I_SQ_;
+    if (r < I_SQ_) { d.W = inp(P, I_WO); d.WT = (bf16*)(ws + WS_WO); d.K = 2048; d.N = 2048; d.kb = r / 32; d.jb = r % 32; return d; } r -= I_SQ_;
+    if (r < I_UP_) { d.W = inp(P, I_WUP); d.WT = (bf16*)(ws + WS_WUP); d.K = 2048; d.N = 11264; d.kb = r / 176; d.jb = r % 176; return d; } r -= I_UP_;
+    d.W = inp(P, I_WDOWN); d.WT = (bf16*)(ws + WS_WDN); d.K = 5632; d.N = 2048; d.kb = r / 32; d.jb = r % 32; return d;
+}
 __device__ __forceinline__ void p0_prologue(const Params& P, const Ctx& C, LAS unsigned char* lds) {
     unsigned char* ws = wsbase(P);
-    constexpr int I_IN = 32 * 88, I_SQ = 32 * 32, I_UP = 32 * 176, I_DN = 88 * 32;
-    constexpr int NITEMS = I_IN + 5 * I_SQ + I_UP + I_DN;
+    constexpr int I_IN = 32 * 88, I_SQ = 32 * 32;
+    constexpr int NITEMS = I_IN + 2 * I_SQ;
     SUBREP(6) for (int it = C.gw; it < NITEMS; it += C.NGW) {
         int r = it;
         if (r < I_IN) { transpose_item(inp(P, I_WIN), 2048, 5568, (bf16*)(ws + WS_WIN), r / 88, r % 88, C.lane, MapIn()); continue; } r -= I_IN;
         if (r < I_SQ) { transpose_item(inp(P, I_WK), 2048, 2048, (bf16*)(ws + WS_WKV), r / 32, r % 32, C.lane, MapId()); continue; } r -= I_SQ;
-        if (r < I_SQ) { transpose_item(inp(P, I_WV), 2048, 2048, (bf16*)(ws + WS_WKV) + (size_t)2048 * 2048, r / 32, r % 32, C.lane, MapId()); continue; } r -= I_SQ;
-        if (r < I_SQ) { transpose_item(inp(P, I_WOUT), 2048, 2048, (bf16*)(ws + WS_WOUT), r / 32, r % 32, C.lane, MapId()); continue; } r -= I_SQ;
-        if (r < I_SQ) { transpose_item(inp(P, I_WQ), 2048, 2048, (bf16*)(ws + WS_WQ), r / 32, r % 32, C.lane, MapId()); continue; } r -= I_SQ;
-        if (r < I_SQ) { transpose_item(inp(P, I_WO), 2048, 2048, (bf16*)(ws + WS_WO), r / 32, r % 32, C.lane, MapId()); continue; } r -= I_SQ;
-        if (r < I_UP) { transpose_item(inp(P, I_WUP), 2048, 11264, (bf16*)(ws + WS_WUP), r / 176, r % 176, C.lane, MapId()); continue; } r -= I_UP;
-        transpose_item(inp(P, I_WDOWN), 5632, 2048, (bf16*)(ws + WS_WDN), r / 32, r % 32, C.lane, MapId());
+        transpose_item(inp(P, I_WV), 2048, 2048, (bf16*)(ws + WS_WKV) + (size_t)2048 * 2048, r / 32, r % 32, C.lane, MapId());
     }
     const int gt = C.bid * NT + C.tid, ngt = C.G * NT;
     {   const float* s_w = inp(P, I_WLORA); const float* s_a = inp(P, I_ALORA); const float* s_g = inp(P, I_GLORA);
@@ -596,43 +607,62 @@
     else { const int rs = row - MP; if ((rs & 7) == 0) prvp = (const bf16*)(ws + WS_SHB) + (size_t)(rs >> 3) * NRCP; }
     const float* mup = inp(P, I_MU);
     const unsigned char* himg = ws + WS_HIMG;
-#define PREP_STAGE(h_, b_) do { int ll = lane; asm volatile("" : "+v"(ll)); _Pragma("unroll") for (int q = 0; q < 8; ++q) { const int i = C.wave + 8 * q; \
+    const bf16* c8 = curp + 3072 + 8 * fq; const bf16* p8 = prvp + 3072 + 8 * fq; const float* m8 = mup + 3072 + 8 * fq;
+    const f32x4 z4 = (f32x4){0.f, 0.f, 0.f, 0.f};
+    const int c00 = hbase * 64 + 4 * fq;
+#define PREP_STAGE(h_, b_, i0_, n_) do { int ll = lane; asm volatile("" : "+v"(ll)); _Pragma("unroll") for (int q = 0; q < (n_); ++q) { const int i = (i0_) + C.wave + 8 * q; \
         __builtin_amdgcn_global_load_lds((const unsigned*)(himg + (size_t)(h_) * PBUF + i * 1024 + ll * 16), (LAS unsigned*)(lds + (b_) * PBUF + i * 1024), 16, 0, 0); } } while (0)
-    PREP_STAGE(hbase, 0);
-    const int c00 = hbase * 64 + 4 * fq;
+#define PREP_SYNC() do { asm volatile("s_waitcnt vmcnt(0)" ::: "memory"); __syncthreads(); } while (0)
+    {
+        PREP_STAGE(hbase, 0, 24, 4);
+        bf16x8 Ag[8];
+#pragma unroll
+        for (int s = 0; s < 8; ++s) { if (s == 4) asm volatile("" ::: "memory");
+            float xs[8]; XS8(c8, p8, m8, 192 + 32 * s, xs);
+#pragma unroll
+            for (int e = 0; e < 8; ++e) xs[e] = sigm(xs[e]);
+            Ag[s] = pack8(xs); }
+        PREP_SYNC();
+        bf16* gb = (bf16*)(ws + WS_G) + (size_t)row * RW + c00;
+        const int lgo = 24576 + fr * 512;
+#pragma unroll 1
+        for (int hh = 0; hh < NH; ++hh) {
+            if (hh + 1 < NH) PREP_STAGE(hbase + hh + 1, (hh + 1) & 1, 24, 4);
+            const LAS unsigned char* wb = lds + (hh & 1) * PBUF;
+#pragma unroll
+            for (int nt = 0; nt < 4; ++nt) {
+                f32x4 accG = z4;
+#pragma unroll
+                for (int s = 0; s < 8; ++s) { const bf16x8 bg = *(const LAS bf16x8*)(wb + lgo + nt * 8192 + (((4 * s + fq) ^ fr) * 16)); accG = __builtin_amdgcn_mfma_f32_16x16x32_bf16(bg, Ag[s], accG, 0, 0, 0); }
+                *(v2u*)(gb + 16 * nt) = (v2u){pk2(accG[0], accG[1]), pk2(accG[2], accG[3])};
+            }
+            gb += 64;
+            PREP_SYNC();
+        }
+    }
+    PREP_STAGE(hbase, 0, 0, 3); if (C.wave < 2) PREP_STAGE(hbase, 0, 56, 1);
     const bf16* c4 = curp + c00; const bf16* p4 = prvp + c00;
     v2u cu[3][4], pu[3][4];
 #pragma unroll
     for (int x = 0; x < 3; ++x)
 #pragma unroll
         for (int nt = 0; nt < 4; ++nt) { cu[x][nt] = *(const v2u*)(c4 + 1024 * x + 16 * nt); pu[x][nt] = *(const v2u*)(p4 + 1024 * x + 16 * nt); }
-    bf16x8 Aw[3], Aa[3], Ag[8];
-    {   const bf16* c8 = curp + 3072 + 8 * fq; const bf16* p8 = prvp + 3072 + 8 * fq; const float* m8 = mup + 3072 + 8 * fq;
-#pragma unroll
-        for (int s = 0; s < 3; ++s) { float xs[8]; XS8(c8, p8, m8, 32 * s, xs);
-#pragma unroll
-            for (int e = 0; e < 8; ++e) xs[e] = tanh_fast(xs[e]);
-            Aw[s] = pack8(xs); }
-#pragma unroll
-        for (int s = 0; s < 3; ++s) { float xs[8]; XS8(c8, p8, m8, 96 + 32 * s, xs); Aa[s] = pack8(xs); }
-        asm volatile("" ::: "memory");
-#pragma unroll
-        for (int s = 0; s < 8; ++s) { if (s == 4) asm volatile("" ::: "memory");
-            float xs[8]; XS8(c8, p8, m8, 192 + 32 * s, xs);
-#pragma unroll
-            for (int e = 0; e < 8; ++e) xs[e] = sigm(xs[e]);
-            Ag[s] = pack8(xs); }
-    }
-    asm volatile("s_waitcnt vmcnt(0)" ::: "memory");
-    __syncthreads();
+    bf16x8 Aw[3], Aa[3];
+#pragma unroll
+    for (int s = 0; s < 3; ++s) { float xs[8]; XS8(c8, p8, m8, 32 * s, xs);
+#pragma unroll
+        for (int e = 0; e < 8; ++e) xs[e] = tanh_fast(xs[e]);
+        Aw[s] = pack8(xs); }
+#pragma unroll
+    for (int s = 0; s < 3; ++s) { float xs[8]; XS8(c8, p8, m8, 96 + 32 * s, xs); Aa[s] = pack8(xs); }
+    PREP_SYNC();
     constexpr size_t SS = SB_STRIDE / 2;
-    const f32x4 z4 = (f32x4){0.f, 0.f, 0.f, 0.f};
-    bf16* sb = (bf16*)(ws + WS_SI) + (size_t)row * RW + c00; float* sw = (float*)(ws + WS_SW) + (size_t)row * RW + c00; bf16* gb = (bf16*)(ws + WS_G) + (size_t)row * RW + c00;
+    bf16* sb = (bf16*)(ws + WS_SI) + (size_t)row * RW + c00; float* sw = (float*)(ws + WS_SW) + (size_t)row * RW + c00;
     float* bonp = (float*)(ws + WS_BON) + (size_t)row * RH + hbase;
-    const int lwo = fr * 192 + fq * 16, lgo = 24576 + fr * 512, lpo = 57344 + fq * 16;
+    const int lwo = fr * 192 + fq * 16, lpo = 57344 + fq * 16;
 #pragma unroll 1
     for (int hh = 0; hh < NH; ++hh) {
-        if (hh + 1 < NH) PREP_STAGE(hbase + hh + 1, (hh + 1) & 1);
+        if (hh + 1 < NH) { PREP_STAGE(hbase + hh + 1, (hh + 1) & 1, 0, 3); if (C.wave < 2) PREP_STAGE(hbase + hh + 1, (hh + 1) & 1, 56, 1); }
         const LAS unsigned char* wb = lds + (hh & 1) * PBUF;
         float ss = 0.f;
 #pragma unroll
@@ -647,12 +677,10 @@
         float bon = 0.f;
 #pragma unroll
         for (int nt = 0; nt < 4; ++nt) {
-            f32x4 accW = z4, accA = z4, accG = z4;
+            f32x4 accW = z4, accA = z4;
 #pragma unroll
             for (int s = 0; s < 3; ++s) { const bf16x8 bw = *(const LAS bf16x8*)(wb + lwo + nt * 3072 + s * 64), ba = *(const LAS bf16x8*)(wb + 12288 + lwo + nt * 3072 + s * 64);
                 accW = __builtin_amdgcn_mfma_f32_16x16x32_bf16(bw, Aw[s], accW, 0, 0, 0); accA = __builtin_amdgcn_mfma_f32_16x16x32_bf16(ba, Aa[s], accA, 0, 0, 0); }
-#pragma unroll
-            for (int s = 0; s < 8; ++s) { const bf16x8 bg = *(const LAS bf16x8*)(wb + lgo + nt * 8192 + (((4 * s + fq) ^ fr) * 16)); accG = __builtin_amdgcn_mfma_f32_16x16x32_bf16(bg, Ag[s], accG, 0, 0, 0); }
             float xr[4], xv[4], xkk[4];
             mix4(cu[0][nt], pu[0][nt], *(const LAS f32x4*)(wb + lpo + 0 * 256 + nt * 64), xr);
             mix4(cu[1][nt], pu[1][nt], *(const LAS f32x4*)(wb + lpo + 1 * 256 + nt * 64), xkk);
@@ -677,23 +705,22 @@
             *(v2u*)(so + 3 * SS) = (v2u){pk2(va[0], va[1]), pk2(va[2], va[3])};
             *(v2u*)(so + 4 * SS) = (v2u){pk2(vb[0], vb[1]), pk2(vb[2], vb[3])};
             *(f32x4*)(sw + 16 * nt) = vw;
-            *(v2u*)(gb + 16 * nt) = (v2u){pk2(accG[0], accG[1]), pk2(accG[2], accG[3])};
         }
         bon += __shfl_xor(bon, 16); bon += __shfl_xor(bon, 32);
         if (fq == 0) bonp[hh] = bon;
-        sb += 64; sw += 64; gb += 64;
+        sb += 64; sw += 64;
         if (hh + 1 < NH) { c4 += 64; p4 += 64;
 #pragma unroll
             for (int x = 0; x < 3; ++x)
 #pragma unroll
                 for (int nt = 0; nt < 4; ++nt) { cu[x][nt] = *(const v2u*)(c4 + 1024 * x + 16 * nt); pu[x][nt] = *(const v2u*)(p4 + 1024 * x + 16 * nt); } }
-        asm volatile("s_waitcnt vmcnt(0)" ::: "memory");
-        __syncthreads();
+        PREP_SYNC();
     }
 #undef PREP_STAGE
-}
-
-constexpr int TC = 32, STEPF = 5 * 64 + 16, STEPQ = STEPF / 4, CHUNKQ = TC * STEPQ;
+#undef PREP_SYNC
+}
+
+constexpr int TC = 32, STEPF = 340;
 template <int CTRL> __device__ __forceinline__ float dppf(float x) { return __builtin_bit_cast(float, __builtin_amdgcn_update_dpp(0, __builtin_bit_cast(int, x), CTRL, 0xF, 0xF, true)); }
 __device__ __forceinline__ float allred16(float x) {
     x += dppf<0xB1>(x);
@@ -711,33 +738,47 @@
         S01 = S01 * (f32x2){w4[0], w4[1]} + t01; S23 = S23 * (f32x2){w4[2], w4[3]} + t23; \
         f32x2 q2 = S01 * (f32x2){r4[0], r4[1]}; q2 = S23 * (f32x2){r4[2], r4[3]} + q2; \
         yout = allred16(q2[0] + q2[1]); } while (0)
-__device__ __forceinline__ void scan_prompt(const Params& P, const Ctx& C, LAS unsigned char* lds, int chain, int rb) {
+__device__ __forceinline__ void ld_bf8(const bf16* p, float (&x)[8]) { const v4u u = *(const v4u*)p; x[0] = bflo(u.x); x[1] = bfhi(u.x); x[2] = bflo(u.y); x[3] = bfhi(u.y); x[4] = bflo(u.z); x[5] = bfhi(u.z); x[6] = bflo(u.w); x[7] = bfhi(u.w); }
+__device__ __forceinline__ void scan_prompt(const Params& P, const Ctx& C, LAS unsigned char* lds, int chain, int rb, bool dodef) {
     unsigned char* ws = wsbase(P);
     const int b = chain >> 4, h = chain & 15, m0 = b * SEQ;
     LAS float* buf = (LAS float*)lds;
     constexpr int NCH = SEQ / TC;
     if (C.wave >= 4) {
-        const int ht = C.tid - 256;
-        const bf16* SB = (const bf16*)(ws + WS_SI); constexpr size_t SBS = SB_STRIDE / 2; const float* SW = (const float*)(ws + WS_SW);
-        v4u stg[7];
-#define SCAN_HLOAD(ck_) do { int htl = ht; asm volatile("" : "+v"(htl)); _Pragma("unroll") for (int q = 0; q < 7; ++q) { const int ip = htl + q * 256; if (ip < TC * 50) { const int t = ip / 50, p = ip - t * 50; \
-            const size_t rowo = (size_t)(m0 + (ck_) * TC + t) * RW + h * 64; const void* src; \
-            if (p < 32) { const int g = p >> 3; const int arr = g == 0 ? 0 : g == 1 ? 1 : g == 2 ? 3 : 4; src = SB + arr * SBS + rowo + 8 * (p & 7); } \
-            else if (p < 34) src = SB + 2 * SBS + rowo + rb * 16 + 8 * (p - 32); \
-            else src = SW + rowo + 4 * (p - 34); \
-            stg[q] = *(const v4u*)src; } } } while (0)
-#define SCAN_HWRITE(ck_) do { int htl = ht; asm volatile("" : "+v"(htl)); LAS float* dbase = buf + ((ck_) & 1) * (TC * STEPF); _Pragma("unroll") for (int q = 0; q < 7; ++q) { const int ip = htl + q * 256; if (ip < TC * 50) { const int t = ip / 50, p = ip - t * 50; \
-            LAS float* d = dbase + t * STEPF; \
-            if (p >= 34) *(LAS v4u*)(d + 64 + 4 * (p - 34)) = stg[q]; \
-            else { const int g = p >> 3; const int off = p < 32 ? (g == 0 ? 0 : g == 1 ? 128 : g == 2 ? 192 : 256) + 8 * (p & 7) : 320 + 8 * (p - 32); \
-                const v4u u = stg[q]; \
-                *(LAS v4u*)(d + off) = (v4u){u.x << 16, u.x & 0xffff0000u, u.y << 16, u.y & 0xffff0000u}; \
-                *(LAS v4u*)(d + off + 4) = (v4u){u.z << 16, u.z & 0xffff0000u, u.w << 16, u.w & 0xffff0000u}; } } } } while (0)
+        const int ht = C.tid - 256, t = ht >> 3, g = ht & 7;
+        const bf16* SB = (const bf16*)(ws + WS_SI) + (size_t)m0 * RW + h * 64 + 8 * g; constexpr size_t SBS = SB_STRIDE / 2;
+        const float* SW = (const float*)(ws + WS_SW) + (size_t)m0 * RW + h * 64 + 8 * g;
+        const bf16* SV = (const bf16*)(ws + WS_SI) + 2 * SBS + (size_t)m0 * RW + h * 64 + rb * 16 + 8 * (g & 1);
+        v4u lr, lk, lb, la, lv; f32x4 lw0, lw1;
+#define SCAN_HLOAD(ck_) do { const int tg = (ck_) * TC + t; const size_t ro = (size_t)tg * RW; \
+            lr = *(const v4u*)(SB + 0 * SBS + ro); lk = *(const v4u*)(SB + 1 * SBS + ro); lb = *(const v4u*)(SB + 4 * SBS + ro); \
+            la = tg + 1 < SEQ ? *(const v4u*)(SB + 3 * SBS + ro + RW) : (v4u){0u, 0u, 0u, 0u}; \
+            lw0 = *(const f32x4*)(SW + ro); lw1 = *(const f32x4*)(SW + ro + 4); lv = *(const v4u*)(SV + ro); } while (0)
+#define SCAN_HWRITE(ck_) do { LAS float* d = buf + ((ck_) & 1) * (TC * STEPF) + t * STEPF; \
+            const float an[8] = {bflo(la.x), bfhi(la.x), bflo(la.y), bfhi(la.y), bflo(la.z), bfhi(la.z), bflo(la.w), bfhi(la.w)}; \
+            const float bb[8] = {bflo(lb.x), bfhi(lb.x), bflo(lb.y), bfhi(lb.y), bflo(lb.z), bfhi(lb.z), bflo(lb.w), bfhi(lb.w)}; \
+            const float kk_[8] = {bflo(lk.x), bfhi(lk.x), bflo(lk.y), bfhi(lk.y), bflo(lk.z), bfhi(lk.z), bflo(lk.w), bfhi(lk.w)}; \
+            float be = 0.f, ka_ = 0.f; _Pragma("unroll") for (int e = 0; e < 8; ++e) { be += bb[e] * an[e]; ka_ += kk_[e] * an[e]; } \
+            be += __shfl_xor(be, 1); be += __shfl_xor(be, 2); be += __shfl_xor(be, 4); ka_ += __shfl_xor(ka_, 1); ka_ += __shfl_xor(ka_, 2); ka_ += __shfl_xor(ka_, 4); \
+            *(LAS v4u*)(d + 0 + 8 * g) = (v4u){lr.x << 16, lr.x & 0xffff0000u, lr.y << 16, lr.y & 0xffff0000u}; *(LAS v4u*)(d + 4 + 8 * g) = (v4u){lr.z << 16, lr.z & 0xffff0000u, lr.w << 16, lr.w & 0xffff0000u}; \
+            *(LAS f32x4*)(d + 64 + 8 * g) = lw0; *(LAS f32x4*)(d + 68 + 8 * g) = lw1; \
+            *(LAS f32x4*)(d + 128 + 8 * g) = (f32x4){kk_[0], kk_[1], kk_[2], kk_[3]}; *(LAS f32x4*)(d + 132 + 8 * g) = (f32x4){kk_[4], kk_[5], kk_[6], kk_[7]}; \
+            *(LAS f32x4*)(d + 192 + 8 * g) = (f32x4){lw0[0] * an[0], lw0[1] * an[1], lw0[2] * an[2], lw0[3] * an[3]}; *(LAS f32x4*)(d + 196 + 8 * g) = (f32x4){lw1[0] * an[4], lw1[1] * an[5], lw1[2] * an[6], lw1[3] * an[7]}; \
+            *(LAS f32x4*)(d + 256 + 8 * g) = (f32x4){bb[0], bb[1], bb[2], bb[3]}; *(LAS f32x4*)(d + 260 + 8 * g) = (f32x4){bb[4], bb[5], bb[6], bb[7]}; \
+            if (g < 2) { *(LAS v4u*)(d + 320 + 8 * g) = (v4u){lv.x << 16, lv.x & 0xffff0000u, lv.y << 16, lv.y & 0xffff0000u}; *(LAS v4u*)(d + 324 + 8 * g) = (v4u){lv.z << 16, lv.z & 0xffff0000u, lv.w << 16, lv.w & 0xffff0000u}; } \
+            if (g == 2) *(LAS f32x2*)(d + 336) = (f32x2){be, ka_}; } while (0)
         SCAN_HLOAD(0); SCAN_HWRITE(0); SCAN_HLOAD(1);
         SCAN_BAR();
+        const int sw = C.bid * 4 + (C.wave - 4), nsw = C.G * 4;
+        f32x4 tv[16]; DefItem di; di.W = nullptr; di.WT = nullptr; di.K = 0; di.N = 0; di.kb = 0; di.jb = 0; bool have = false;
         for (int ck = 0; ck < NCH; ++ck) {
             if (ck + 1 < NCH) SCAN_HWRITE(ck + 1);
             if (ck + 2 < NCH) SCAN_HLOAD(ck + 2);
+            if (dodef) {
+                const int ph = ck % 5, it = sw + nsw * (ck / 5);
+                if (ph == 0 && it < NDEF) { di = def_item(P, ws, it); transpose_load(di.W, di.N, di.kb, di.jb, C.lane, MapId(), tv); have = true; }
+                if (ph == 2 && have) { transpose_store(di.K, di.WT, di.kb, di.jb, C.lane, tv); have = false; }
+            }
             SCAN_BAR();
         }
 #undef SCAN_HLOAD
@@ -746,21 +787,30 @@
         float* Y = (float*)(ws + WS_Y);
         const int rowl = C.lane >> 4, cl = C.lane & 15, irow = rb * 16 + C.wave * 4 + rowl;
         f32x2 S01 = (f32x2){0.f, 0.f}, S23 = (f32x2){0.f, 0.f};
-        float yk = 0.f;
+        float sa = 0.f, yk = 0.f;
         SCAN_BAR();
         for (int ck = 0; ck < NCH; ++ck) {
             const LAS float* cb = buf + (ck & 1) * (TC * STEPF);
             f32x4 r4 = *(const LAS f32x4*)(cb + 0 * 64 + 4 * cl), w4 = *(const LAS f32x4*)(cb + 1 * 64 + 4 * cl), k4 = *(const LAS f32x4*)(cb + 2 * 64 + 4 * cl);
-            f32x4 a4 = *(const LAS f32x4*)(cb + 3 * 64 + 4 * cl), b4 = *(const LAS f32x4*)(cb + 4 * 64 + 4 * cl); float v = cb[320 + C.wave * 4 + rowl];
+            f32x4 q4 = *(const LAS f32x4*)(cb + 3 * 64 + 4 * cl), b4 = *(const LAS f32x4*)(cb + 4 * 64 + 4 * cl); float v = cb[320 + C.wave * 4 + rowl]; f32x2 bk = *(const LAS f32x2*)(cb + 336);
 #pragma unroll 4
             for (int t = 0; t < TC; ++t) {
                 const LAS float* nb = cb + (t + 1 < TC ? t + 1 : t) * STEPF;
                 const f32x4 nr = *(const LAS f32x4*)(nb + 0 * 64 + 4 * cl), nw = *(const LAS f32x4*)(nb + 1 * 64 + 4 * cl), nk = *(const LAS f32x4*)(nb + 2 * 64 + 4 * cl);
-                const f32x4 na = *(const LAS f32x4*)(nb + 3 * 64 + 4 * cl), nbb = *(const LAS f32x4*)(nb + 4 * 64 + 4 * cl); const float nv = nb[320 + C.wave * 4 + rowl];
-                float y; SCAN_STEP(S01, S23, r4, w4, k4, a4, b4, v, y);
+                const f32x4 nq = *(const LAS f32x4*)(nb + 3 * 64 + 4 * cl), nbb = *(const LAS f32x4*)(nb + 4 * 64 + 4 * cl); const float nv = nb[320 + C.wave * 4 + rowl]; const f32x2 nbk = *(const LAS f32x2*)(nb + 336);
+                f32x2 d2 = S01 * (f32x2){q4[0], q4[1]}; d2 = S23 * (f32x2){q4[2], q4[3]} + d2;
+                const float dd = allred16(d2[0] + d2[1]);
+                const float san = sa * bk[0] + (v * bk[1] + dd);
+                const f32x2 sa2 = (f32x2){sa, sa}, v2 = (f32x2){v, v};
+                f32x2 t01 = v2 * (f32x2){k4[0], k4[1]}, t23 = v2 * (f32x2){k4[2], k4[3]};
+                t01 = sa2 * (f32x2){b4[0], b4[1]} + t01; t23 = sa2 * (f32x2){b4[2], b4[3]} + t23;
+                S01 = S01 * (f32x2){w4[0], w4[1]} + t01; S23 = S23 * (f32x2){w4[2], w4[3]} + t23;
+                f32x2 y2 = S01 * (f32x2){r4[0], r4[1]}; y2 = S23 * (f32x2){r4[2], r4[3]} + y2;
+                const float y = allred16(y2[0] + y2[1]);
+                sa = san;
                 yk = (cl == (t & 15)) ? y : yk;
                 if ((t & 15) == 15) Y[(size_t)(m0 + ck * TC + (t & ~15) + cl) * RW + h * 64 + irow] = yk;
-                r4 = nr; w4 = nw; k4 = nk; a4 = na; b4 = nbb; v = nv;
+                r4 = nr; w4 = nw; k4 = nk; q4 = nq; b4 = nbb; v = nv; bk = nbk;
             }
             SCAN_BAR();
         }
@@ -780,7 +830,7 @@
     const f32x4 s4 = *(const f32x4*)(swkv + ((size_t)chain * 64 + irow) * 64 + 4 * cl);
     f32x2 S01 = (f32x2){s4[0], s4[1]}, S23 = (f32x2){s4[2], s4[3]};
     float yk = 0.f;
-#pragma unroll 2
+#pragma unroll 4
     for (int t = 0; t < 8; ++t) {
         const bf16* ut = ub + t * RW;
         const f32x4 r4 = ld_bf4(ut + 0 * SBS + lo), k4 = ld_bf4(ut + 1 * SBS + lo), a4 = ld_bf4(ut + 3 * SBS + lo), b4 = ld_bf4(ut + 4 * SBS + lo);
@@ -1065,16 +1115,19 @@
     }
     SEAM(1);
     for (int rep_ = 0; rep_ < NREP(2); ++rep_) if (IN(2)) { PH_CTX();
-        SUBREP(0) for (int tk = C.bid; tk < 640; tk += C.G) {
-            if (tk < 512) { const int b = tk >> 7, r0 = (tk & 127) * 16; conv_task<16>(P, C, lds, b * SEQ + r0, r0, -1); }
-            else { const int sb = tk - 512; conv_task<8>(P, C, lds, MP + 8 * sb, 0, sb); }
-        }
-        SUBREP(1) for (int tk = C.bid; tk < 144; tk += C.G) prep_task<8>(P, C, lds, tk >> 1, (tk & 1) * 8);
+        {   int cs = C.bid, cst = C.G, cn = (640 - C.bid + C.G - 1) / C.G;
+            if (C.G == 256) { if (C.bid < 112) { cst = 112; cn = 4; } else { cs = 448 + (C.bid - 112); cst = 144; cn = (cs + 144 < 640) ? 2 : 1; } }
+            SUBREP(0) for (int i = 0; i < cn; ++i) { const int tk = cs + i * cst;
+                if (tk < 512) { const int b = tk >> 7, r0 = (tk & 127) * 16; conv_task<16>(P, C, lds, b * SEQ + r0, r0, -1); }
+                else { const int sb = tk - 512; conv_task<8>(P, C, lds, MP + 8 * sb, 0, sb); } } }
+        SUBREP(1) for (int tk = (C.G == 256 ? C.bid - 112 : C.bid); tk < 144; tk += C.G) if (tk >= 0) prep_task<8>(P, C, lds, tk >> 1, (tk & 1) * 8);
     }
     SEAM(2);
     for (int rep_ = 0; rep_ < NREP(3); ++rep_) if (IN(3)) { PH_CTX();
         const float* swkv = inp(P, I_SWKV);
-        SUBREP(2) for (int tk = C.bid; tk < 256; tk += C.G) scan_prompt(P, C, lds, tk >> 2, tk & 3);
+        SUBREP(2) for (int tk = C.bid; tk < 256; tk += C.G) scan_prompt(P, C, lds, tk >> 2, tk & 3, C.G == 256 && sr_ == 0);
+        { const int nsw = C.G * 4, per = (SEQ / TC + 2) / 5; const int done_upto = (C.G == 256 ? nsw * per : 0);
+          for (int it = done_upto + C.gw; it < NDEF; it += C.NGW) { const DefItem di = def_item(P, ws, it); transpose_item(di.W, di.K, di.N, di.WT, di.kb, di.jb, C.lane, MapId()); } }
         SUBREP(3) for (int tk = C.bid; tk < 4096; tk += C.G) scan_sample(P, C, swkv, tk >> 1, tk & 1);
     }
     SEAM(3);
```

Result: faster. 2.092 ms (-3.9%).
